# Performance work log

Measured on AMD Instinct MI355X. Metric: run time of the kernel, lower is better.

Reference implementation:

```python
"""One inference step (DEPTH = 1 layer) of a hybrid streaming encoder trunk.

Each layer: h = x; n = RMSNorm(h); z = n @ w_in (one combined input projection whose
columns are partitioned among the head groups); head group A = forgetting attention
(FoX, 8 heads x 128, per-frame causal, logit[t,s] += sum_{s<j<=t} log f_j); head group
B = S5 diagonal complex state-space layer (64 channel groups of 16, each driving a
64-dim complex state, ZOH, associative scan) followed by GELU + sigmoid-weighted GLU;
each branch output is multiplied by its own SiLU gate path; the gated branch outputs
are concatenated and sent through ONE output projection; residual add; then the
Gemma-3n style per-layer embedding: h += RMSNorm(p[i] @ w_pe) * sigmoid(h @ w_pg).
A final RMSNorm closes the trunk.

Inputs: x_prompt (BATCH, SEQ, D_MODEL), x_sample (DEC_BATCH, DEC_SEQ, D_MODEL),
p_prompt (DEPTH, BATCH, SEQ, 256), p_sample (DEPTH, DEC_BATCH, DEC_SEQ, 256),
cache_k / cache_v (DEPTH, DEC_BATCH, PAST_LEN, N_HEADS, HEAD_DIM),
cache_logf (DEPTH, DEC_BATCH, PAST_LEN, N_HEADS),
state_ssm_re / state_ssm_im (DEPTH, DEC_BATCH, N_GROUPS, STATE), then the weights.

Returns (y_prompt, y_sample,
  k_prompt (DEPTH, BATCH, SEQ, N_HEADS, HEAD_DIM), v_prompt (same),
  logf_prompt (DEPTH, BATCH, SEQ, N_HEADS),
  ssm_re_prompt, ssm_im_prompt (DEPTH, BATCH, N_GROUPS, STATE),
  k_sample (DEPTH, DEC_BATCH, DEC_SEQ, N_HEADS, HEAD_DIM), v_sample (same),
  logf_sample (DEPTH, DEC_BATCH, DEC_SEQ, N_HEADS),
  ssm_re_sample, ssm_im_sample (DEPTH, DEC_BATCH, N_GROUPS, STATE)).
"""
import math
import jax, jax.numpy as jnp
from jax import lax

D_MODEL = 2048
BATCH = 4
SEQ = 8192
DEPTH = 1
DEC_BATCH = 32
DEC_SEQ = 32
PAST_LEN = 4096

D_MIX = D_MODEL
D_ATT = D_MIX // 2
D_SSM = D_MIX - D_ATT
HEAD_DIM = 128
N_HEADS = D_ATT // HEAD_DIM
SSM_GROUP = 16
N_GROUPS = D_SSM // SSM_GROUP
STATE = 64
D_PLE = 256
Q_BLOCK = 128
EPS = 1e-6
NEG_INF = -1e30

OFF_K = D_ATT
OFF_V = 2 * D_ATT
OFF_F = 3 * D_ATT
OFF_GA = 3 * D_ATT + N_HEADS
OFF_U = 4 * D_ATT + N_HEADS
OFF_GS = OFF_U + D_SSM
D_IN = OFF_GS + D_SSM


def _rmsnorm(x, g):
    xf = x.astype(jnp.float32)
    y = xf * lax.rsqrt(jnp.mean(xf * xf, axis=-1, keepdims=True) + EPS)
    return (y * g.astype(jnp.float32)).astype(x.dtype)


def _fox_block(q, cq, qpos, k, v, ck_t, kpos):
    s = jnp.einsum('bthd,bshd->bhts', q, k, preferred_element_type=jnp.float32) * (HEAD_DIM ** -0.5)
    bias = jnp.transpose(cq.astype(jnp.float32), (0, 2, 1))[..., :, None] - ck_t[:, :, None, :]
    mask = kpos[None, :] <= qpos[:, None]
    s = jnp.where(mask, s + bias, NEG_INF)
    pr = jax.nn.softmax(s, axis=-1)
    return jnp.einsum('bhts,bshd->bthd', pr.astype(v.dtype), v)


def _fox_attention(q, cq, qpos, k, v, ck, kpos):
    b, t = q.shape[0], q.shape[1]
    ck_t = jnp.transpose(ck.astype(jnp.float32), (0, 2, 1))
    if t <= Q_BLOCK:
        return _fox_block(q, cq, qpos, k, v, ck_t, kpos)
    nb = t // Q_BLOCK
    qb = q.reshape(b, nb, Q_BLOCK, N_HEADS, HEAD_DIM).transpose(1, 0, 2, 3, 4)
    cqb = cq.reshape(b, nb, Q_BLOCK, N_HEADS).transpose(1, 0, 2, 3)
    pb = qpos.reshape(nb, Q_BLOCK)
    ob = lax.map(lambda a: _fox_block(a[0], a[1], a[2], k, v, ck_t, kpos), (qb, cqb, pb))
    return ob.transpose(1, 0, 2, 3, 4).reshape(b, t, N_HEADS, HEAD_DIM)


def _ssm_combine(left, right):
    a1, b1 = left
    a2, b2 = right
    return a1 * a2, a2 * b1 + b2


def _s5(u, h0_re, h0_im, a_re, a_im, log_dt, b_re, b_im, c_re, c_im, d_skip, w_glu):
    f32 = jnp.float32
    b, t, _ = u.shape
    ug = u.astype(f32).reshape(b, t, N_GROUPS, SSM_GROUP)
    lam = lax.complex(a_re.astype(f32), a_im.astype(f32))
    dt = jnp.exp(log_dt.astype(f32))[:, None]
    a_bar = jnp.exp(lam * dt)
    b_bar = ((a_bar - 1.0) / lam)[:, :, None] * lax.complex(b_re.astype(f32), b_im.astype(f32))
    bu = jnp.einsum('gpc,btgc->btgp', b_bar, ug.astype(jnp.complex64))
    if h0_re is not None:
        h0 = lax.complex(h0_re.astype(f32), h0_im.astype(f32))
        bu = bu.at[:, 0].add(a_bar * h0)
    a_seq = jnp.broadcast_to(a_bar, (1, t, N_GROUPS, STATE))
    _, hs = lax.associative_scan(_ssm_combine, (a_seq, bu), axis=1)
    c = lax.complex(c_re.astype(f32), c_im.astype(f32))
    y = jnp.real(jnp.einsum('gcp,btgp->btgc', c, hs)) + d_skip.astype(f32).reshape(N_GROUPS, SSM_GROUP) * ug
    y = jax.nn.gelu(y.reshape(b, t, D_SSM))
    y = y * jax.nn.sigmoid(y @ w_glu.astype(f32))
    h_last = hs[:, -1]
    return y.astype(u.dtype), jnp.real(h_last), jnp.imag(h_last)


def _layer(h, pe, past, g_in, w_in, b_f, a_re, a_im, log_dt, b_re, b_im, c_re, c_im,
           d_skip, w_glu, w_out, w_pe, g_pe, w_pg):
    bsz, t, _ = h.shape
    n = _rmsnorm(h, g_in)
    z = n @ w_in
    q, k, v, fl, ga, u, gs = jnp.split(z, [OFF_K, OFF_V, OFF_F, OFF_GA, OFF_U, OFF_GS], axis=-1)
    q = q.reshape(bsz, t, N_HEADS, HEAD_DIM)
    k = k.reshape(bsz, t, N_HEADS, HEAD_DIM)
    v = v.reshape(bsz, t, N_HEADS, HEAD_DIM)
    logf = jax.nn.log_sigmoid((fl + b_f).astype(jnp.float32))
    if past is None:
        k_all, v_all, logf_all, h0_re, h0_im = k, v, logf, None, None
        n_past = 0
    else:
        k_past, v_past, logf_past, h0_re, h0_im = past
        n_past = k_past.shape[1]
        k_all = jnp.concatenate([k_past.astype(k.dtype), k], axis=1)
        v_all = jnp.concatenate([v_past.astype(v.dtype), v], axis=1)
        logf_all = jnp.concatenate([logf_past.astype(jnp.float32), logf], axis=1)
    c_all = jnp.cumsum(logf_all, axis=1)
    kpos = jnp.arange(n_past + t)
    qpos = n_past + jnp.arange(t)
    att = _fox_attention(q, c_all[:, n_past:], qpos, k_all, v_all, c_all, kpos).reshape(bsz, t, D_ATT)
    ssm, s_re, s_im = _s5(u, h0_re, h0_im, a_re, a_im, log_dt, b_re, b_im, c_re, c_im, d_skip, w_glu)
    mixed = jnp.concatenate([att * jax.nn.silu(ga), ssm * jax.nn.silu(gs)], axis=-1)
    h = h + mixed @ w_out
    e = _rmsnorm(pe @ w_pe, g_pe)
    h = h + e * jax.nn.sigmoid(h @ w_pg)
    return h, k, v, logf, s_re, s_im


def _trunk(x, p, past, g_in, w_in, b_f, a_re, a_im, log_dt, b_re, b_im, c_re, c_im,
           d_skip, w_glu, w_out, w_pe, g_pe, w_pg, g_final):
    h = x
    ks, vs, lfs, srs, sis = [], [], [], [], []
    for i in range(DEPTH):
        lp = None if past is None else (past[0][i], past[1][i], past[2][i], past[3][i], past[4][i])
        h, k, v, lf, sr, si = _layer(h, p[i], lp, g_in[i], w_in[i], b_f[i], a_re[i], a_im[i], log_dt[i],
                                     b_re[i], b_im[i], c_re[i], c_im[i], d_skip[i], w_glu[i], w_out[i],
                                     w_pe[i], g_pe[i], w_pg[i])
        ks.append(k)
        vs.append(v)
        lfs.append(lf)
        srs.append(sr)
        sis.append(si)
    y = _rmsnorm(h, g_final)
    return y, jnp.stack(ks), jnp.stack(vs), jnp.stack(lfs), jnp.stack(srs), jnp.stack(sis)


def setup_inputs(seed: int = 0) -> dict:
    key = jax.random.key(seed)
    ks = jax.random.split(key, 32)
    nrm = jax.random.normal
    f32 = jnp.float32
    x_prompt = nrm(ks[0], (BATCH, SEQ, D_MODEL), f32)
    x_sample = nrm(ks[1], (DEC_BATCH, DEC_SEQ, D_MODEL), f32)
    p_prompt = nrm(ks[2], (DEPTH, BATCH, SEQ, D_PLE), f32)
    p_sample = nrm(ks[3], (DEPTH, DEC_BATCH, DEC_SEQ, D_PLE), f32)
    cache_k = nrm(ks[4], (DEPTH, DEC_BATCH, PAST_LEN, N_HEADS, HEAD_DIM), f32)
    cache_v = nrm(ks[5], (DEPTH, DEC_BATCH, PAST_LEN, N_HEADS, HEAD_DIM), f32)
    cache_logf = jax.nn.log_sigmoid(2.0 + nrm(ks[6], (DEPTH, DEC_BATCH, PAST_LEN, N_HEADS), f32))
    state_ssm_re = 0.1 * nrm(ks[7], (DEPTH, DEC_BATCH, N_GROUPS, STATE), f32)
    state_ssm_im = 0.1 * nrm(ks[8], (DEPTH, DEC_BATCH, N_GROUPS, STATE), f32)
    g_in = 1.0 + 0.02 * nrm(ks[9], (DEPTH, D_MODEL), f32)
    w_in = nrm(ks[10], (DEPTH, D_MODEL, D_IN), f32) * D_MODEL ** -0.5
    b_f = 2.0 + 0.1 * nrm(ks[11], (DEPTH, N_HEADS), f32)
    a_re = -0.5 + 0.01 * nrm(ks[12], (DEPTH, N_GROUPS, STATE), f32)
    a_im = math.pi * jnp.arange(STATE, dtype=f32) + 0.01 * nrm(ks[13], (DEPTH, N_GROUPS, STATE), f32)
    log_dt = jax.random.uniform(ks[14], (DEPTH, N_GROUPS), f32, math.log(1e-3), math.log(1e-1))
    b_re = nrm(ks[15], (DEPTH, N_GROUPS, STATE, SSM_GROUP), f32) * (2 * SSM_GROUP) ** -0.5
    b_im = nrm(ks[16], (DEPTH, N_GROUPS, STATE, SSM_GROUP), f32) * (2 * SSM_GROUP) ** -0.5
    c_re = nrm(ks[17], (DEPTH, N_GROUPS, SSM_GROUP, STATE), f32) * STATE ** -0.5
    c_im = nrm(ks[18], (DEPTH, N_GROUPS, SSM_GROUP, STATE), f32) * STATE ** -0.5
    d_skip = nrm(ks[19], (DEPTH, D_SSM), f32)
    w_glu = nrm(ks[20], (DEPTH, D_SSM, D_SSM), f32) * D_SSM ** -0.5
    w_out = nrm(ks[21], (DEPTH, D_MIX, D_MODEL), f32) * D_MIX ** -0.5
    w_pe = nrm(ks[22], (DEPTH, D_PLE, D_MODEL), f32) * D_PLE ** -0.5
    g_pe = 1.0 + 0.02 * nrm(ks[23], (DEPTH, D_MODEL), f32)
    w_pg = nrm(ks[24], (DEPTH, D_MODEL, D_MODEL), f32) * D_MODEL ** -0.5
    g_final = 1.0 + 0.02 * nrm(ks[25], (D_MODEL,), f32)
    return {'x_prompt': x_prompt, 'x_sample': x_sample, 'p_prompt': p_prompt, 'p_sample': p_sample,
            'cache_k': cache_k, 'cache_v': cache_v, 'cache_logf': cache_logf,
            'state_ssm_re': state_ssm_re, 'state_ssm_im': state_ssm_im,
            'g_in': g_in, 'w_in': w_in, 'b_f': b_f, 'a_re': a_re, 'a_im': a_im, 'log_dt': log_dt,
            'b_re': b_re, 'b_im': b_im, 'c_re': c_re, 'c_im': c_im, 'd_skip': d_skip, 'w_glu': w_glu,
            'w_out': w_out, 'w_pe': w_pe, 'g_pe': g_pe, 'w_pg': w_pg, 'g_final': g_final}


def reference(x_prompt, x_sample, p_prompt, p_sample, cache_k, cache_v, cache_logf,
              state_ssm_re, state_ssm_im, g_in, w_in, b_f, a_re, a_im, log_dt, b_re, b_im,
              c_re, c_im, d_skip, w_glu, w_out, w_pe, g_pe, w_pg, g_final):
    y_prompt, k_p, v_p, lf_p, sr_p, si_p = _trunk(
        x_prompt, p_prompt, None, g_in, w_in, b_f, a_re, a_im, log_dt, b_re, b_im, c_re, c_im,
        d_skip, w_glu, w_out, w_pe, g_pe, w_pg, g_final)
    y_sample, k_s, v_s, lf_s, sr_s, si_s = _trunk(
        x_sample, p_sample, (cache_k, cache_v, cache_logf, state_ssm_re, state_ssm_im),
        g_in, w_in, b_f, a_re, a_im, log_dt, b_re, b_im, c_re, c_im,
        d_skip, w_glu, w_out, w_pe, g_pe, w_pg, g_final)
    return (y_prompt, y_sample, k_p, v_p, lf_p, sr_p, si_p, k_s, v_s, lf_s, sr_s, si_s)
```

## Files before the change

### kernel.hip

```cpp
#include <hip/hip_runtime.h>
#include <cstdio>
#include <cstdint>

#ifndef MK_ONE_LAUNCH
#define MK_ONE_LAUNCH 1
#endif
#ifndef DBG_GP
#define DBG_GP 0
#endif

namespace pg8 {
#define PG8_LAS __attribute__((address_space(3)))
typedef unsigned short bf16_t;
typedef short bf16x8 __attribute__((ext_vector_type(8)));
typedef float f32x4 __attribute__((ext_vector_type(4)));
typedef unsigned u32x4 __attribute__((ext_vector_type(4)));
constexpr int BM = 256, BK = 64, HALF = 128, HTB = HALF * BK * 2  , STAGE_BYTES = 8 * HTB, NXCD = 8, WGM = 8;

__host__ __device__ __forceinline__ int lds_byte(int r, int c) { const int st = (r >> 4) * 2 + (c >> 5), rr = r & 15, cc = c & 31, ob = rr * 64 + cc * 2; return st * 1024 + (ob ^ (((ob >> 9) & 1) << 5)); }
__host__ __device__ __forceinline__ void stage_rc(int b, int& R, int& C) { const int st = b / 1024, sb = b % 1024, swz = sb ^ (((sb >> 9) & 1) << 5); R = (st >> 1) * 16 + swz / 64; C = (st & 1) * 32 + (swz % 64) / 2; }
__host__ __device__ __forceinline__ int perm32(int rho) { const int n = rho >> 4, i = rho & 15; return 8 * (i >> 2) + 4 * n + (i & 3); }

struct Unit { int pm, pn, g; };
struct Gemm { int lda, ldb, K; };

struct StaticOrder {
    const bf16_t* A; const bf16_t* Bt; size_t ta, tb;
    int nM, nN, nwg, G, c;
    __device__ void init(const bf16_t* A_, const bf16_t* Bt_, int lda, int ldb, int M, int N, int G_, int c_) { A = A_; Bt = Bt_; ta = (size_t)BM * lda * 2; tb = (size_t)BM * ldb * 2; nM = M / BM; nN = N / BM; nwg = nM * nN; G = G_; c = c_; }
    __device__ bool next(int i, Unit& u) const {
        const long L = (long)i * G + c; if (L >= nwg) return false;
        int wgid = (int)L; { const int q = nwg / NXCD, r = nwg % NXCD, xcd = wgid % NXCD, off = wgid / NXCD; wgid = (xcd < r ? xcd * (q + 1) : r * (q + 1) + (xcd - r) * q) + off; }
        const int nig = WGM * nN, gid = wgid / nig, fm = gid * WGM, gsz = (nM - fm) < WGM ? (nM - fm) : WGM;
        u.pm = fm + ((wgid % nig) % gsz); u.pn = (wgid % nig) / gsz; u.g = 0; return true;
    }
    __device__ __forceinline__ const char* a_ptr(const Unit& u) const { return (const char*)A + (size_t)u.pm * ta; }
    __device__ __forceinline__ const char* b_ptr(const Unit& u) const { return (const char*)Bt + (size_t)u.pn * tb; }
    __device__ __forceinline__ void a_ready(const Unit&) const {}
    __device__ __forceinline__ void done(const Unit&) const {}
};

__device__ __forceinline__ unsigned cvt_pk_bf16(float lo, float hi) { unsigned r; asm volatile("v_cvt_pk_bf16_f32 %0, %1, %2" : "=v"(r) : "v"(lo), "v"(hi)); return r; }
__device__ __forceinline__ float bf_lo(unsigned w) { return __uint_as_float(w << 16); }
__device__ __forceinline__ float bf_hi(unsigned w) { return __uint_as_float(w & 0xffff0000u); }
__device__ __forceinline__ float sigmoidf_(float x) { return __builtin_amdgcn_rcpf(1.0f + __builtin_amdgcn_exp2f(-1.4426950408889634f * x)); }
__device__ __forceinline__ float siluf_(float x) { return x * sigmoidf_(x); }
__device__ __forceinline__ float gelu_tanh_(float x) { const float t = 0.7978845608028654f * (x + 0.044715f * x * x * x); return x * sigmoidf_(2.0f * t); }
__device__ __forceinline__ u32x4 pack8f(const f32x4& a, const f32x4& b) { u32x4 w; w.x = cvt_pk_bf16(a[0], a[1]); w.y = cvt_pk_bf16(a[2], a[3]); w.z = cvt_pk_bf16(b[0], b[1]); w.w = cvt_pk_bf16(b[2], b[3]); return w; }

template <class Epi, class Sched, bool ALIGN_EPI = false, bool SP2 = false>
__device__ __forceinline__ void gemm_phase(PG8_LAS unsigned char* lds, const Gemm g, const Sched& S, const Epi& E) {
    const int tid = threadIdx.x, wid = __builtin_amdgcn_readfirstlane(tid >> 6), lane = tid & 63, wr = wid >> 2, wc = wid & 3, fr = lane & 15, fq = lane >> 4;
    const int K = g.K, nt = K / BK;
    unsigned voffA[2], voffB[2];
#pragma unroll
    for (int i = 0; i < 2; ++i) { int R, C; stage_rc(tid * 16 + i * 8192, R, C); const int Rb = Epi::PERM ? ((R & ~31) + perm32(R & 31)) : R;
        voffA[i] = (unsigned)(R * g.lda + C) * 2u; voffB[i] = (unsigned)(Rb * g.ldb + C) * 2u; }
    const size_t kstep = (size_t)(BK * 2);
    const size_t hstepA = (size_t)HALF * g.lda * 2, hstepB = (size_t)HALF * g.ldb * 2;
    const unsigned ldsw = (unsigned)wid * 1024u;
    const int aoff = lds_byte(wr * 64 + fr, fq * 8), boff = lds_byte(wc * 32 + fr, fq * 8);
#define PG8_SA(b, h) (((b) * 2 + (h)) * HTB)
#define PG8_SB(b, h) ((4 + (b) * 2 + (h)) * HTB)
#define PG8_STAGE(bufoff, gbase, voff) do { _Pragma("unroll") for (int _i = 0; _i < 2; ++_i) \
        __builtin_amdgcn_global_load_lds((const unsigned*)((const char*)(gbase) + (voff)[_i]), (PG8_LAS unsigned*)(lds + (bufoff) + ldsw + _i * 8192), 16, 0, 0); } while (0)
#define PG8_LDA(dst, b, h) do { _Pragma("unroll") for (int m = 0; m < 4; ++m) _Pragma("unroll") for (int k = 0; k < 2; ++k) dst[m][k] = *(const PG8_LAS bf16x8*)(lds + PG8_SA(b, h) + aoff + m * 2048 + k * 1024); } while (0)
#define PG8_LDB(dst, b, h) do { _Pragma("unroll") for (int n = 0; n < 2; ++n) _Pragma("unroll") for (int k = 0; k < 2; ++k) dst[n][k] = *(const PG8_LAS bf16x8*)(lds + PG8_SB(b, h) + boff + n * 2048 + k * 1024); } while (0)
#define PG8_MMA(ai, bj, At, Bt) do { __builtin_amdgcn_s_setprio(1); _Pragma("unroll") for (int m = 0; m < 4; ++m) _Pragma("unroll") for (int n = 0; n < 2; ++n) _Pragma("unroll") for (int k = 0; k < 2; ++k) \
        acc[ai][bj][m][n] = __builtin_amdgcn_mfma_f32_16x16x32_bf16(Bt[n][k], At[m][k], acc[ai][bj][m][n], 0, 0, 0); __builtin_amdgcn_s_setprio(0); } while (0)
#define PG8_WAIT_V(n) asm volatile("s_waitcnt vmcnt(" #n ")" ::: "memory")
#define PG8_WAIT_L(n) asm volatile("s_waitcnt lgkmcnt(" #n ")" ::: "memory")
#define PG8_BAR __builtin_amdgcn_s_barrier()
#define PG8_SCHED __builtin_amdgcn_sched_barrier(0)
    Unit cur, nxt; int ui = 0;
    if (!S.next(0, cur)) return;
    f32x4 acc[2][2][4][2];
#pragma unroll
    for (int a = 0; a < 2; ++a)
#pragma unroll
        for (int b = 0; b < 2; ++b)
#pragma unroll
            for (int m = 0; m < 4; ++m)
#pragma unroll
                for (int n = 0; n < 2; ++n) acc[a][b][m][n] = (f32x4){0.f, 0.f, 0.f, 0.f};
    bf16x8 At[4][2], B0[2][2], B1[2][2];
    const char* cA = S.a_ptr(cur); const char* cB = S.b_ptr(cur);
    S.a_ready(cur);
    if constexpr (SP2) {
        PG8_STAGE(PG8_SB(0, 0), cB, voffB); PG8_STAGE(PG8_SB(0, 1), cB + hstepB, voffB); PG8_STAGE(PG8_SA(0, 0), cA, voffA); PG8_STAGE(PG8_SA(0, 1), cA + hstepA, voffA);
        if (wr == 1) PG8_BAR;
        PG8_WAIT_V(2); PG8_BAR;
        PG8_STAGE(PG8_SB(1, 0), cB + kstep, voffB); PG8_STAGE(PG8_SA(1, 0), cA + kstep, voffA); PG8_STAGE(PG8_SB(1, 1), cB + hstepB + kstep, voffB);
        PG8_WAIT_V(6); PG8_BAR;
    } else {
        PG8_STAGE(PG8_SB(0, 0), cB, voffB); PG8_STAGE(PG8_SA(0, 0), cA, voffA); PG8_STAGE(PG8_SB(0, 1), cB + hstepB, voffB); PG8_STAGE(PG8_SA(0, 1), cA + hstepA, voffA);
        if (wr == 1) PG8_BAR;
        PG8_WAIT_V(4); PG8_BAR;
        PG8_STAGE(PG8_SB(1, 0), cB + kstep, voffB); PG8_STAGE(PG8_SA(1, 0), cA + kstep, voffA); PG8_STAGE(PG8_SB(1, 1), cB + hstepB + kstep, voffB);
        PG8_WAIT_V(6); PG8_BAR;
    }
    for (;;) {
        const bool has_next = S.next(ui + 1, nxt);
        const char* nA = has_next ? S.a_ptr(nxt) : cA; const char* nB = has_next ? S.b_ptr(nxt) : cB;
        for (int t = 0; t < nt; t += 2) {
            const bool last = (t == nt - 2);
            const char* a1 = cA + (size_t)(t + 1) * kstep;
            const char* a2 = last ? nA : cA + (size_t)(t + 2) * kstep; const char* b2 = last ? nB : cB + (size_t)(t + 2) * kstep;
            const char* a3 = a2 + kstep; const char* b3 = b2 + kstep;
            if (last && has_next) S.a_ready(nxt);
            if constexpr (SP2) {
            PG8_LDB(B0, 0, 0); PG8_LDB(B1, 0, 1); PG8_SCHED; PG8_LDA(At, 0, 0); PG8_STAGE(PG8_SA(1, 1), a1 + hstepA, voffA);
            PG8_WAIT_V(8); PG8_WAIT_L(0); PG8_BAR; PG8_MMA(0, 0, At, B0); PG8_MMA(0, 1, At, B1); PG8_BAR; PG8_SCHED;
            PG8_LDA(At, 0, 1); PG8_STAGE(PG8_SB(0, 0), b2, voffB); PG8_STAGE(PG8_SB(0, 1), b2 + hstepB, voffB); PG8_STAGE(PG8_SA(0, 0), a2, voffA);
            PG8_WAIT_V(8); PG8_WAIT_L(0); PG8_BAR; PG8_MMA(1, 0, At, B0); PG8_MMA(1, 1, At, B1); PG8_BAR; PG8_SCHED;
            PG8_LDB(B0, 1, 0); PG8_LDB(B1, 1, 1); PG8_SCHED; PG8_LDA(At, 1, 0); PG8_STAGE(PG8_SA(0, 1), a2 + hstepA, voffA);
            PG8_WAIT_V(8); PG8_WAIT_L(0); PG8_BAR; PG8_MMA(0, 0, At, B0); PG8_MMA(0, 1, At, B1); PG8_BAR; PG8_SCHED;
            PG8_LDA(At, 1, 1); PG8_STAGE(PG8_SB(1, 0), b3, voffB); PG8_STAGE(PG8_SB(1, 1), b3 + hstepB, voffB); PG8_STAGE(PG8_SA(1, 0), a3, voffA);
            PG8_WAIT_V(8); PG8_WAIT_L(0); PG8_BAR; PG8_MMA(1, 0, At, B0); PG8_MMA(1, 1, At, B1); PG8_BAR; PG8_SCHED;
            } else {
            PG8_LDB(B0, 0, 0); PG8_SCHED; PG8_LDA(At, 0, 0); PG8_STAGE(PG8_SA(1, 1), a1 + hstepA, voffA);
            PG8_WAIT_L(8); PG8_BAR; PG8_WAIT_L(0); PG8_MMA(0, 0, At, B0); PG8_BAR; PG8_SCHED;
            PG8_LDB(B1, 0, 1); PG8_STAGE(PG8_SB(0, 0), b2, voffB);
            PG8_BAR; PG8_WAIT_L(0); PG8_MMA(0, 1, At, B1); PG8_BAR;
            PG8_LDA(At, 0, 1); PG8_STAGE(PG8_SA(0, 0), a2, voffA);
            PG8_BAR; PG8_WAIT_L(0); PG8_MMA(1, 0, At, B0); PG8_BAR; PG8_SCHED;
            PG8_STAGE(PG8_SB(0, 1), b2 + hstepB, voffB);
            PG8_WAIT_V(6); PG8_BAR; PG8_MMA(1, 1, At, B1); PG8_BAR;
            PG8_LDB(B0, 1, 0); PG8_SCHED; PG8_LDA(At, 1, 0); PG8_STAGE(PG8_SA(0, 1), a2 + hstepA, voffA);
            PG8_WAIT_L(8); PG8_BAR; PG8_WAIT_L(0); PG8_MMA(0, 0, At, B0); PG8_BAR; PG8_SCHED;
            PG8_LDB(B1, 1, 1); PG8_STAGE(PG8_SB(1, 0), b3, voffB);
            PG8_BAR; PG8_WAIT_L(0); PG8_MMA(0, 1, At, B1); PG8_BAR;
            PG8_LDA(At, 1, 1); PG8_STAGE(PG8_SA(1, 0), a3, voffA);
            PG8_BAR; PG8_WAIT_L(0); PG8_MMA(1, 0, At, B0); PG8_BAR; PG8_SCHED;
            PG8_STAGE(PG8_SB(1, 1), b3 + hstepB, voffB);
            PG8_WAIT_V(6); PG8_BAR; PG8_MMA(1, 1, At, B1); PG8_BAR;
            }
        }
        if constexpr (ALIGN_EPI) { if (wr == 0) PG8_BAR; }
        if constexpr (!Epi::AFTER_DRAIN) { E(acc, cur, wr, wc, fr, fq); S.done(cur); }
        if (!has_next) break;
#pragma unroll
        for (int a = 0; a < 2; ++a)
#pragma unroll
            for (int b = 0; b < 2; ++b)
#pragma unroll
                for (int m = 0; m < 4; ++m)
#pragma unroll
                    for (int n = 0; n < 2; ++n) acc[a][b][m][n] = (f32x4){0.f, 0.f, 0.f, 0.f};
        cur = nxt; cA = nA; cB = nB; ++ui;
        if constexpr (ALIGN_EPI) { if (wr == 1) PG8_BAR; }
    }
    PG8_WAIT_V(0);
    if constexpr (!ALIGN_EPI) { if (wr == 0) PG8_BAR; }
    PG8_BAR;
    if constexpr (Epi::AFTER_DRAIN) { E.fused(acc, cur, wr, wc, fr, fq, lds, wid, lane); S.done(cur); }
#undef PG8_SA
#undef PG8_SB
#undef PG8_STAGE
#undef PG8_LDA
#undef PG8_LDB
#undef PG8_MMA
#undef PG8_WAIT_V
#undef PG8_WAIT_L
#undef PG8_BAR
#undef PG8_SCHED
}
}

namespace att {
typedef unsigned short bf16;
typedef short bf16x8 __attribute__((ext_vector_type(8)));
typedef short s16x4 __attribute__((ext_vector_type(4)));
typedef float f32x16 __attribute__((ext_vector_type(16)));
typedef float f32x4 __attribute__((ext_vector_type(4)));
typedef unsigned u32x4 __attribute__((ext_vector_type(4)));
constexpr int D = 128, NW = 8, QBLK = 32, KVBLK = 64, QB = NW * QBLK;
constexpr int QP = 1024, KP = 1024, OP = 2048, GPI = 1024;
constexpr int SHM_V = KVBLK * D * 2, SHM_K = KVBLK * D * 2;
constexpr int LDS_BYTES = 2 * SHM_V + 2 * SHM_K + NW * 64 * 4;
constexpr float SCALE = 0.08838834764831845f, THR = 8.f;
template <class A, class Bt> struct same_t { static constexpr bool v = false; };
template <class A> struct same_t<A, A> { static constexpr bool v = true; };

#define KSWZ(row, colB) ((row) * 256 + ((colB) ^ (((row) & 7) << 4)))
#define SBAR() __builtin_amdgcn_sched_barrier(0)
__device__ __forceinline__ int v_st(int k, int c) { const int kk = (k & ~0xC) | ((k & 4) << 1) | ((k & 8) >> 1); return ((kk >> 3) * 4 + (c >> 5)) * 512 + ((kk & 7) * 32 + (c & 31)) * 2; }
__device__ __forceinline__ int v_rd_base(int lane) { return ((lane & 3) << 3) | (((lane >> 2) & 3) << 6) | (((lane >> 4) & 1) << 5) | (((lane >> 5) & 1) << 8); }
constexpr int v_rd_off(int d0, int ks, int half) { return d0 * 512 + ks * 4096 + half * 2048; }
__device__ __forceinline__ int crow(int r, int hi) { return (r & 3) + 8 * (r >> 2) + 4 * hi; }
__device__ __forceinline__ unsigned cvtpk(float lo, float hi) { unsigned r; asm volatile("v_cvt_pk_bf16_f32 %0, %1, %2" : "=v"(r) : "v"(lo), "v"(hi)); return r; }
__device__ __forceinline__ bf16x8 pack8(f32x4 a, f32x4 b) { u32x4 w = {cvtpk(a[0], a[1]), cvtpk(a[2], a[3]), cvtpk(b[0], b[1]), cvtpk(b[2], b[3])}; return *reinterpret_cast<bf16x8*>(&w); }
__device__ __forceinline__ bf16x8 ld8h(const bf16* p) { return *reinterpret_cast<const bf16x8*>(p); }

__device__ __forceinline__ void mask_tile(f32x16& p0, f32x16& p1, int dq) {
    const float NEG = -__builtin_inff();
#pragma unroll
    for (int r = 0; r < 16; ++r) {
        const int c = (r & 3) + 8 * (r >> 2);
        if (dq - c < 0) p0[r] = NEG;
        if (dq - c - 32 < 0) p1[r] = NEG;
    }
}
__device__ __forceinline__ void partialSM(f32x16& p0, f32x16& p1, float& m_reg, float& mn, float& alpha) {
    float pmax = p0[0]; for (int r = 1; r < 16; ++r) pmax = fmaxf(pmax, p0[r]); for (int r = 0; r < 16; ++r) pmax = fmaxf(pmax, p1[r]);
    { auto rr = __builtin_amdgcn_permlane32_swap(__float_as_uint(pmax), __float_as_uint(pmax), false, false);
      pmax = fmaxf(__uint_as_float(rr[0]), __uint_as_float(rr[1])); }
    constexpr float C2 = 1.4426950408889634f * SCALE;
    if (__builtin_expect(__all((pmax - m_reg) * SCALE <= THR), 1)) { mn = m_reg; alpha = 1.f; }
    else { mn = fmaxf(m_reg, pmax); alpha = __builtin_amdgcn_exp2f((m_reg - mn) * C2); m_reg = mn; }
    const float mnL = -mn * C2;
    for (int r = 0; r < 16; ++r) p0[r] = fmaf(p0[r], C2, mnL); for (int r = 0; r < 16; ++r) p1[r] = fmaf(p1[r], C2, mnL);
    for (int r = 0; r < 16; ++r) p0[r] = __builtin_amdgcn_exp2f(p0[r]);
}
__device__ __forceinline__ void finishSM(f32x16& p0, f32x16& p1, float alpha, float& l_reg, bf16x8& pa0, bf16x8& pa1, bf16x8& pa2, bf16x8& pa3) {
    for (int r = 0; r < 16; ++r) p1[r] = __builtin_amdgcn_exp2f(p1[r]);
    float ps = 0; for (int r = 0; r < 16; ++r) ps += p0[r]; for (int r = 0; r < 16; ++r) ps += p1[r];
    { auto rr = __builtin_amdgcn_permlane32_swap(__float_as_uint(ps), __float_as_uint(ps), false, false);
      ps = __uint_as_float(rr[0]) + __uint_as_float(rr[1]); }
    l_reg = l_reg * alpha + ps;
#define PK4(P, B_, OUT) do { unsigned a0 = cvtpk(P[B_+0], P[B_+1]), a1 = cvtpk(P[B_+2], P[B_+3]);                          \
        unsigned b0 = cvtpk(P[B_+4], P[B_+5]), b1 = cvtpk(P[B_+6], P[B_+7]);                                             \
        auto r0 = __builtin_amdgcn_permlane32_swap(a0, b0, false, false); auto r1 = __builtin_amdgcn_permlane32_swap(a1, b1, false, false); \
        u32x4 w = {r0[0], r1[0], r0[1], r1[1]}; OUT = *reinterpret_cast<bf16x8*>(&w); } while (0)
    PK4(p0, 0, pa0); PK4(p0, 8, pa1); PK4(p1, 0, pa2); PK4(p1, 8, pa3);
#undef PK4
}
__device__ __forceinline__ void loadck(f32x16& p0, f32x16& p1, const float* CK, int off  ) { const float* ckt = CK + off;
#pragma unroll
    for (int g = 0; g < 4; ++g) { const f32x4 a = *(const f32x4*)(ckt + 8 * g), b = *(const f32x4*)(ckt + 32 + 8 * g);
        p0[4 * g] = a[0]; p0[4 * g + 1] = a[1]; p0[4 * g + 2] = a[2]; p0[4 * g + 3] = a[3];
        p1[4 * g] = b[0]; p1[4 * g + 1] = b[1]; p1[4 * g + 2] = b[2]; p1[4 * g + 3] = b[3]; }
}
template <int KB, bool SK>
__device__ __forceinline__ void qkt(f32x16& p0, f32x16& p1, const char* K_lds, int r32, int hi, const bf16x8* qr, float cqv, bool act) {
    if (SK && !act) { const float NEG = -__builtin_inff();
#pragma unroll
        for (int r = 0; r < 16; ++r) { p0[r] = NEG; p1[r] = NEG; } return; }
#pragma unroll
    for (int r = 0; r < 16; ++r) { p0[r] = cqv - p0[r]; p1[r] = cqv - p1[r]; }
    const char* kb[4];
#pragma unroll
    for (int dd = 0; dd < 4; ++dd) kb[dd] = K_lds + KB * SHM_K + KSWZ(r32, (dd * 16 + hi * 8) * 2);
#pragma unroll
    for (int d0 = 0; d0 < 8; ++d0) { const char* a = kb[d0 & 3] + (d0 >> 2) * 128;
        bf16x8 b0 = *reinterpret_cast<const bf16x8*>(a);
        bf16x8 b1 = *reinterpret_cast<const bf16x8*>(a + 32 * 256);
        p0 = __builtin_amdgcn_mfma_f32_32x32x16_bf16(b0, qr[d0], p0, 0, 0, 0);
        p1 = __builtin_amdgcn_mfma_f32_32x32x16_bf16(b1, qr[d0], p1, 0, 0, 0);
        if (d0 == 3) SBAR(); }
}
template <int VB, int ND>
__device__ __forceinline__ void pv_tile(f32x16* o, int vb0, bf16x8 pa0, bf16x8 pa1, bf16x8 pa2, bf16x8 pa3) {
#define TRRD(dst, off) asm volatile("ds_read_b64_tr_b16 %0, %1 offset:%2" : "=&v"(dst) : "v"(vb0), "i"(off) : "memory")
#define PV_D0(d0) do { s16x4 l0, l1, l2, l3, h0, h1, h2, h3; constexpr int b_ = VB * SHM_V + v_rd_off(d0, 0, 0); \
        TRRD(l0, b_); TRRD(h0, b_ + 2048); TRRD(l1, b_ + 4096); TRRD(h1, b_ + 6144); TRRD(l2, b_ + 8192); TRRD(h2, b_ + 10240); TRRD(l3, b_ + 12288); TRRD(h3, b_ + 14336); \
        asm volatile("s_waitcnt lgkmcnt(0)" ::: "memory"); SBAR();   \
        o[d0] = __builtin_amdgcn_mfma_f32_32x32x16_bf16((bf16x8){l0[0], l0[1], l0[2], l0[3], h0[0], h0[1], h0[2], h0[3]}, pa0, o[d0], 0, 0, 0);   \
        o[d0] = __builtin_amdgcn_mfma_f32_32x32x16_bf16((bf16x8){l1[0], l1[1], l1[2], l1[3], h1[0], h1[1], h1[2], h1[3]}, pa1, o[d0], 0, 0, 0);   \
        o[d0] = __builtin_amdgcn_mfma_f32_32x32x16_bf16((bf16x8){l2[0], l2[1], l2[2], l2[3], h2[0], h2[1], h2[2], h2[3]}, pa2, o[d0], 0, 0, 0);   \
        o[d0] = __builtin_amdgcn_mfma_f32_32x32x16_bf16((bf16x8){l3[0], l3[1], l3[2], l3[3], h3[0], h3[1], h3[2], h3[3]}, pa3, o[d0], 0, 0, 0); } while (0)
    PV_D0(0); if constexpr (ND == 4) { PV_D0(1); PV_D0(2); PV_D0(3); }
#undef PV_D0
#undef TRRD
}

template <class TKV> struct BlockRef { const bf16* Q; const TKV* K; const TKV* V; const TKV* Kn; const TKV* Vn; bf16* O; const bf16* G; const float* CQ; const float* CK; int np, P0, jhi; };
struct Seam { bf16x8 qr[8]; bf16x8 st_v0, st_v1, st_k0, st_k1; f32x4 sf0, sf1, sf2, sf3; };

#define TBASE(ref, base, basen, k0, half) ((F32 && (k0) >= (ref).np) ? (const char*)(basen) : (const char*)((base) + (size_t)((k0) + 32 * (half)) * KP))
#define VMW() asm volatile("s_waitcnt vmcnt(0)" ::: "memory")
#define VMWN(n) asm volatile("s_waitcnt vmcnt(%0)" :: "i"(n) : "memory")
#define SLOAD_H(ref, k0) do { S.st_v0 = *(const bf16x8*)(TBASE(ref, (ref).V, (ref).Vn, k0, 0) + rofs); S.st_v1 = *(const bf16x8*)(TBASE(ref, (ref).V, (ref).Vn, k0, 1) + rofs);              \
                              S.st_k0 = *(const bf16x8*)(TBASE(ref, (ref).K, (ref).Kn, k0, 0) + rofs); S.st_k1 = *(const bf16x8*)(TBASE(ref, (ref).K, (ref).Kn, k0, 1) + rofs); } while (0)
#define SWRITE_HK(bf) do { *(bf16x8*)(K_lds + (bf) * SHM_K + kws) = S.st_k0; *(bf16x8*)(K_lds + (bf) * SHM_K + kws + 32 * 256) = S.st_k1; } while (0)
#define SWRITE_HV(bf) do { *(bf16x8*)(V_lds + (bf) * SHM_V + vst0) = S.st_v0; *(bf16x8*)(V_lds + (bf) * SHM_V + vst0 + 8192) = S.st_v1; } while (0)
#define SWRITE_H(bf) do { SWRITE_HV(bf); SWRITE_HK(bf); } while (0)
#define SLOAD_FK(ref, k0) do { const char* r0_ = TBASE(ref, (ref).K, (ref).Kn, k0, 0) + rofs; const char* r1_ = TBASE(ref, (ref).K, (ref).Kn, k0, 1) + rofs; \
                               S.sf0 = *(const f32x4*)r0_; S.sf1 = *(const f32x4*)(r0_ + 16); S.sf2 = *(const f32x4*)r1_; S.sf3 = *(const f32x4*)(r1_ + 16); } while (0)
#define SLOAD_FV(ref, k0) do { const char* r0_ = TBASE(ref, (ref).V, (ref).Vn, k0, 0) + rofs; const char* r1_ = TBASE(ref, (ref).V, (ref).Vn, k0, 1) + rofs; \
                               S.sf0 = *(const f32x4*)r0_; S.sf1 = *(const f32x4*)(r0_ + 16); S.sf2 = *(const f32x4*)r1_; S.sf3 = *(const f32x4*)(r1_ + 16); } while (0)
#define SWRITE_KF(bf) do { *(bf16x8*)(K_lds + (bf) * SHM_K + kws) = pack8(S.sf0, S.sf1); *(bf16x8*)(K_lds + (bf) * SHM_K + kws + 32 * 256) = pack8(S.sf2, S.sf3); } while (0)
#define SWRITE_VF(bf) do { *(bf16x8*)(V_lds + (bf) * SHM_V + vst0) = pack8(S.sf0, S.sf1); *(bf16x8*)(V_lds + (bf) * SHM_V + vst0 + 8192) = pack8(S.sf2, S.sf3); } while (0)

template <class TKV, bool SOLO>
__device__ __forceinline__ void fox_prime(const BlockRef<TKV>& cur, char* lds, Seam& S) {
    constexpr bool F32 = same_t<TKV, float>::v;
    const int tid = threadIdx.x, wid = __builtin_amdgcn_readfirstlane(tid >> 6), lane = tid & 63, r32 = lane & 31, hi = lane >> 5;
    const int wq = SOLO ? 0 : wid;
    const int sr = tid >> 4, sc = (tid & 15) * 8, kws = KSWZ(sr, sc * 2); char* K_lds = lds + 2 * SHM_V;
    const unsigned rofs = (unsigned)(sr * KP + sc) * (unsigned)sizeof(TKV);
    constexpr int kb0 = 0;
#pragma unroll
    for (int d0 = 0; d0 < 8; ++d0) S.qr[d0] = ld8h(cur.Q + (size_t)(wq * QBLK + r32) * QP + d0 * 16 + hi * 8);
    if constexpr (F32) { SLOAD_FK(cur, kb0); VMW(); SWRITE_KF(0); SBAR(); SLOAD_FV(cur, kb0); }
    else { SLOAD_H(cur, kb0); VMW(); SWRITE_HK(0); }
    __syncthreads();
}
template <class TKV, bool SOLO>
__device__ __forceinline__ void fox_block(const BlockRef<TKV>& cur, const BlockRef<TKV>& nxt, char* lds, Seam& S) {
    constexpr bool F32 = same_t<TKV, float>::v;
    constexpr bool SK = false;
    const int tid = threadIdx.x, wid = __builtin_amdgcn_readfirstlane(tid >> 6), lane = tid & 63, r32 = lane & 31, hi = lane >> 5;
    const int wq = SOLO ? 0 : wid;
    constexpr bool wact = true;
    constexpr int j_lo = 0, kbn = 0;
    const int NT = cur.jhi;
    const int qlo = cur.P0 + wq * QBLK, qm = qlo + r32 - 4 * hi;
    char* V_lds = lds; char* K_lds = lds + 2 * SHM_V;
    constexpr int ND = SOLO ? 1 : 4;
    float m_reg = -1e30f, l_reg = 0; f32x16 o[ND] = {};
    const int sr = tid >> 4, sc = (tid & 15) * 8, vst0 = v_st(sr, sc), kws = KSWZ(sr, sc * 2);
    const unsigned rofs = (unsigned)(sr * KP + sc) * (unsigned)sizeof(TKV);
    const int vb0 = (int)(uintptr_t)V_lds + v_rd_base(lane) + (SOLO ? (wid & 3) * 512 : 0);
    const float cqv = cur.CQ[wq * QBLK + r32];
#define RESC(a) do { if (__any((a) < 1.f)) { for (int d_ = 0; d_ < ND; ++d_) for (int r = 0; r < 16; ++r) o[d_][r] *= (a); } } while (0)
#define KBASE(t) ((j_lo + (t)) * KVBLK)
#define MASKT(P0_, P1_, t) do { const int kb_ = KBASE(t); if (wact && kb_ + KVBLK - 1 > qlo) mask_tile(P0_, P1_, qm - kb_); } while (0)
#define LOADCK(P0_, P1_, t) do { if (wact) loadck(P0_, P1_, cur.CK, KBASE(t) + 4 * hi); } while (0)
    constexpr int NQL = 8;
#define SEAM_K0() do { VMWN(NQL); if constexpr (F32) { SWRITE_KF(0); SBAR(); SLOAD_FV(nxt, kbn); } else { SWRITE_HK(0); } SBAR(); } while (0)
    f32x16 pA0, pA1, pB0, pB1; float mnA, mnB, alA, alB; bf16x8 pa0, pa1, pa2, pa3;
    LOADCK(pA0, pA1, 0);
    if constexpr (F32) { VMW(); SWRITE_VF(0); SBAR(); } else { SWRITE_HV(0); SBAR(); }
    if (NT > 1) { if constexpr (F32) SLOAD_FK(cur, KBASE(1)); else SLOAD_H(cur, KBASE(1)); }
    SBAR(); qkt<0, SK>(pA0, pA1, K_lds, r32, hi, S.qr, cqv, wact);
    if (NT > 1) { LOADCK(pB0, pB1, 1); SBAR(); }
    if constexpr (F32) { if (NT > 1) { VMW(); SWRITE_KF(1); SBAR(); SLOAD_FV(cur, KBASE(1)); } }
    MASKT(pA0, pA1, 0); partialSM(pA0, pA1, m_reg, mnA, alA);
    if (NT > 1) { VMW(); if constexpr (F32) { SWRITE_VF(1); SBAR(); if (NT > 2) SLOAD_FK(cur, KBASE(2)); } else SWRITE_H(1); }
    __syncthreads();
#define HALF_STEP(PX0, PX1, mnX, alX, PY0, PY1, alY, t, KB, VB, SB) do {                                                      \
        SBAR(); qkt<KB, SK>(PX0, PX1, K_lds, r32, hi, S.qr, cqv, wact);                                                       \
        finishSM(PY0, PY1, alY, l_reg, pa0, pa1, pa2, pa3); SBAR();                                                           \
        if ((t) + 1 < NT) { if constexpr (F32) { VMW(); SWRITE_KF(SB); SBAR(); SLOAD_FV(cur, KBASE((t) + 1)); }               \
                            else { SLOAD_H(cur, KBASE((t) + 1)); } SBAR(); LOADCK(PY0, PY1, (t) + 1); SBAR(); }               \
        pv_tile<VB, ND>(o, vb0, pa0, pa1, pa2, pa3); MASKT(PX0, PX1, (t)); partialSM(PX0, PX1, m_reg, mnX, alX);        \
        __syncthreads();                                                                                                      \
        if ((t) + 1 < NT) { VMW(); if constexpr (F32) { SWRITE_VF(SB); SBAR(); if ((t) + 2 < NT) SLOAD_FK(cur, KBASE((t) + 2)); } \
                            else { SWRITE_H(SB); } }                                                                          \
        RESC(alX); __syncthreads(); } while (0)
    for (int t = 1; t + 1 < NT; t += 2) {
        HALF_STEP(pB0, pB1, mnB, alB, pA0, pA1, alA, t, 1, 0, 0);
        HALF_STEP(pA0, pA1, mnA, alA, pB0, pB1, alB, t + 1, 0, 1, 1);
    }
    const bool even = (NT & 1) == 0;
    if (even) { SBAR(); qkt<1, SK>(pB0, pB1, K_lds, r32, hi, S.qr, cqv, wact); SBAR(); }
    if constexpr (F32) { SLOAD_FK(nxt, kbn); SBAR(); } else { SLOAD_H(nxt, kbn); SBAR(); }
    { const int wqn = SOLO ? 0 : wid;
#pragma unroll
      for (int d0 = 0; d0 < 8; ++d0) S.qr[d0] = ld8h(nxt.Q + (size_t)(wqn * QBLK + r32) * QP + d0 * 16 + hi * 8); }
    SBAR();
    finishSM(pA0, pA1, alA, l_reg, pa0, pa1, pa2, pa3); SBAR();
    pv_tile<0, ND>(o, vb0, pa0, pa1, pa2, pa3);
    if (even) { MASKT(pB0, pB1, NT - 1); partialSM(pB0, pB1, m_reg, mnB, alB); __syncthreads(); RESC(alB);
        finishSM(pB0, pB1, alB, l_reg, pa0, pa1, pa2, pa3); SBAR(); pv_tile<1, ND>(o, vb0, pa0, pa1, pa2, pa3); }
    SBAR(); SEAM_K0();
    if (!SOLO || wid < 4) {
        const float inv = __builtin_amdgcn_rcpf(l_reg);
        const int cb = SOLO ? (wid & 3) * 32 : 0;
        bf16* Ow = cur.O + (size_t)(wq * QBLK + r32) * OP + 4 * hi + cb; const bf16* Gw = cur.G + (size_t)(wq * QBLK + r32) * GPI + 4 * hi + cb;
#pragma unroll
        for (int d0 = 0; d0 < ND; ++d0) {
#pragma unroll
            for (int g = 0; g < 4; ++g) { const uint2 gt = *(const uint2*)(Gw + d0 * 32 + 8 * g);
                uint2 w; w.x = cvtpk(o[d0][4 * g] * inv * __uint_as_float(gt.x << 16), o[d0][4 * g + 1] * inv * __uint_as_float(gt.x & 0xffff0000u));
                w.y = cvtpk(o[d0][4 * g + 2] * inv * __uint_as_float(gt.y << 16), o[d0][4 * g + 3] * inv * __uint_as_float(gt.y & 0xffff0000u));
                *(uint2*)(Ow + d0 * 32 + 8 * g) = w; }
            asm volatile("" ::: "memory"); }
    }
    __syncthreads();
#undef RESC
#undef KBASE
#undef MASKT
#undef LOADCK
#undef SEAM_K0
#undef HALF_STEP
}
#undef TBASE
#undef VMW
#undef VMWN
#undef SLOAD_H
#undef SWRITE_HK
#undef SWRITE_HV
#undef SWRITE_H
#undef SLOAD_FK
#undef SLOAD_FV
#undef SWRITE_KF
#undef SWRITE_VF
}

constexpr int DM = 2048, NB = 4, SEQ = 8192, DECB = 32, DECS = 32, PAST = 4096, NH = 8, HD = 128, DATT = 1024, DSSM = 1024, NG = 64, NST = 64, DPLE = 256;
constexpr int MP = NB * SEQ, MS = DECB * DECS, MT = MP + MS;
constexpr int DIN = 6152, OFF_F = 3072;
constexpr int NIN = 6144;
constexpr int CHUNK = 32, NCH = MT / CHUNK, UHROWS = NCH, UHLD = 640;
constexpr int NSSM_ITEMS = NG * 5;
constexpr int CSLD = 4160;
constexpr float EPS = 1e-6f;
constexpr size_t O_YP = 0, O_YS = O_YP + (size_t)MP * DM, O_KP = O_YS + (size_t)MS * DM, O_VP = O_KP + (size_t)MP * DATT, O_LFP = O_VP + (size_t)MP * DATT,
                 O_SRP = O_LFP + (size_t)MP * NH, O_SIP = O_SRP + NB * NG * NST, O_KS = O_SIP + NB * NG * NST, O_VS = O_KS + (size_t)MS * DATT, O_LFS = O_VS + (size_t)MS * DATT,
                 O_SRS = O_LFS + (size_t)MS * NH, O_SIS = O_SRS + DECB * NG * NST, O_END = O_SIS + DECB * NG * NST;
constexpr size_t MiB = 1u << 20;
constexpr size_t WS_CTL = 0, CTL_ZERO_BYTES = 1 * MiB;
constexpr size_t WS_WIN_T = 1 * MiB, WS_WGLU_T = 25 * MiB, WS_WOUT_T = 27 * MiB, WS_WPE_T = 35 * MiB, WS_WPG_T = 36 * MiB;
constexpr size_t WS_MW_T = 44 * MiB, WS_BP_T = 84 * MiB, WS_A32 = 100 * MiB, WS_LOGF = 101 * MiB, WS_CP = 103 * MiB, WS_CS = 104 * MiB;
constexpr size_t WS_ESS = 109 * MiB, WS_H2SS = 114 * MiB, WS_RSTDE = 119 * MiB;
constexpr size_t WS_XN = 120 * MiB, WS_PB = 252 * MiB, WS_Q = 270 * MiB, WS_K = 336 * MiB, WS_V = 402 * MiB, WS_SGA = 468 * MiB, WS_SGS = 534 * MiB;
constexpr size_t WS_UH = 600 * MiB, WS_SBUF = 684 * MiB, WS_YACT = 724 * MiB, WS_MIXED = 790 * MiB, WS_HB = 922 * MiB, WS_E = 1054 * MiB, WS_QSS = 1186 * MiB, WS_KSS = 1191 * MiB, WS_END = 1196 * MiB;
constexpr size_t WS_GP = 1200 * MiB;
static_assert(WS_LOGF + (size_t)MT * 8 * 4 <= WS_CP && WS_CS + (size_t)DECB * NH * CSLD * 4 <= WS_ESS && WS_ESS + (size_t)MT * 32 * 4 <= WS_H2SS && WS_H2SS + (size_t)MT * 32 * 4 <= WS_RSTDE, "ws map a");
static_assert(WS_XN + (size_t)MT * DM * 2 <= WS_PB && WS_PB + (size_t)MT * DPLE * 2 <= WS_Q && WS_Q + (size_t)MT * DATT * 2 <= WS_K && WS_UH + (size_t)(NG * UHROWS + 256) * UHLD * 2 <= WS_SBUF, "ws map b");
static_assert(WS_SBUF + (size_t)NSSM_ITEMS * 256 * 128 * 4 <= WS_YACT && WS_YACT + (size_t)MT * DSSM * 2 <= WS_MIXED && WS_MIXED + (size_t)MT * DM * 2 <= WS_HB && WS_E + (size_t)MT * DM * 2 <= WS_QSS && WS_QSS + (size_t)MT * 32 * 4 <= WS_KSS && WS_KSS + (size_t)MT * 32 * 4 <= WS_END, "ws map c");
constexpr int CW_TMO = 0, CW_BAR = 4096;

constexpr int NWAVES = 8, NTHR = 512;
constexpr int RING_OFF = 0, RING_BYTES = 131072, LDSCTL_OFF = RING_BYTES, MISC_OFF = LDSCTL_OFF + 320, LDS_BYTES = 147456;

#define GAS __attribute__((address_space(1)))
#define LAS __attribute__((address_space(3)))
typedef unsigned short bf16;
typedef unsigned v4u __attribute__((ext_vector_type(4)));
typedef unsigned v2u __attribute__((ext_vector_type(2)));
typedef float f32x4 __attribute__((ext_vector_type(4)));
typedef float f32x2 __attribute__((ext_vector_type(2)));
#define LDS_WAIT() asm volatile("s_waitcnt lgkmcnt(0)" ::: "memory")
#define VM_WAIT() asm volatile("s_waitcnt vmcnt(0)" ::: "memory")
__device__ __forceinline__ unsigned f2bf(float f) { unsigned u = __builtin_bit_cast(unsigned, f); return (u + 0x7fffu + ((u >> 16) & 1u)) >> 16; }
__device__ __forceinline__ unsigned pk2(float lo, float hi) { return f2bf(lo) | (f2bf(hi) << 16); }
__device__ __forceinline__ float wave_sum(float v) {
#pragma unroll
    for (int o = 1; o < 64; o <<= 1) v += __shfl_xor(v, o);
    return v;
}

#define XB_TMO      128
#define XB_XCNT(j)  (256  + 64 * (j))
#define XB_XSUB(j)  (1280 + 64 * (j))
#define XB_XGEN(j)  (2304 + 64 * (j))
#define XB_TOP      3328
#define XB_TOPGEN   3392
#define XCD_BAR_WORDS 3456
#define XB_SPIN_CAP (1u << 22)
__device__ __forceinline__ unsigned xb_ld(unsigned* p)              { return __hip_atomic_load(p, __ATOMIC_RELAXED, __HIP_MEMORY_SCOPE_AGENT); }
__device__ __forceinline__ unsigned xb_add(unsigned* p, unsigned v) { return __hip_atomic_fetch_add(p, v, __ATOMIC_RELAXED, __HIP_MEMORY_SCOPE_AGENT); }
__device__ __forceinline__ unsigned xb_xcc_id() { return (unsigned)__builtin_amdgcn_s_getreg((3 << 11) | 20) & 0xFu; }
#define XB_SPIN(cond, bar) do { unsigned _sp = 0; while (cond) { __builtin_amdgcn_s_sleep(1); \
    if ((++_sp & 255u) == 0u) { if (xb_ld(&(bar)[XB_TMO])) break; if (_sp > XB_SPIN_CAP) { atomicAdd(&(bar)[XB_TMO], 1u); break; } } } } while (0)
struct XcdBarrier { unsigned* bar; unsigned x; volatile LAS unsigned* st; };
__device__ __forceinline__ XcdBarrier xcd_barrier_post(unsigned* bar, volatile LAS unsigned* st) {
    XcdBarrier b; b.bar = bar; b.x = xb_xcc_id(); b.st = st;
    if (threadIdx.x == 0) (void)xb_add(&bar[XB_XCNT(b.x)], 1u);
    return b;
}
__device__ __forceinline__ void xcd_barrier_complete(unsigned* bar, unsigned x, unsigned& nloc, unsigned& nx) {
    const unsigned G = gridDim.x * gridDim.y * gridDim.z;
    unsigned sum, cnt, mine, sp = 0u;
    for (;;) {
        sum = 0u; cnt = 0u; mine = 0u;
#pragma unroll
        for (unsigned j = 0; j < 16; ++j) { const unsigned c = xb_ld(&bar[XB_XCNT(j)]); sum += c; cnt += (c > 0u) ? 1u : 0u; mine = (j == x) ? c : mine; }
        if (sum == G) break;
        __builtin_amdgcn_s_sleep(1);
        if ((++sp & 255u) == 0u) { if (xb_ld(&bar[XB_TMO])) break; if (sp > XB_SPIN_CAP) { atomicAdd(&bar[XB_TMO], 1u); break; } }
    }
    nloc = mine > 0u ? mine : 1u; nx = cnt > 0u ? cnt : 1u;
}
__device__ __forceinline__ void xcd_barrier(const XcdBarrier& b) {
    asm volatile("s_waitcnt vmcnt(0)" ::: "memory");
    __syncthreads();
    if (threadIdx.x == 0) {
        unsigned* bar = b.bar;
        __builtin_amdgcn_s_waitcnt(0);
        unsigned nloc = b.st[0], nx = b.st[1];
        if (nloc == 0u) { xcd_barrier_complete(bar, b.x, nloc, nx); b.st[0] = nloc; b.st[1] = nx; }
        const unsigned old = xb_add(&bar[XB_XSUB(b.x)], 1u);
        const unsigned gen = old / nloc;
        if (old + 1u == (gen + 1u) * nloc) {
            __builtin_amdgcn_fence(__ATOMIC_RELEASE, "agent");
            asm volatile("s_waitcnt vmcnt(0)" ::: "memory");
            const unsigned og = xb_add(&bar[XB_TOP], 1u);
            const unsigned tg = og / nx;
            if (og + 1u == (tg + 1u) * nx) xb_add(&bar[XB_TOPGEN], 1u);
            else XB_SPIN(xb_ld(&bar[XB_TOPGEN]) == tg, bar);
            __builtin_amdgcn_fence(__ATOMIC_ACQUIRE, "agent");
            xb_add(&bar[XB_XGEN(b.x)], 1u);
            asm volatile("s_waitcnt vmcnt(0)" ::: "memory");
        } else {
            XB_SPIN(xb_ld(&bar[XB_XGEN(b.x)]) == gen, bar);
            __builtin_amdgcn_fence(__ATOMIC_ACQUIRE, "agent");
            asm volatile("s_waitcnt vmcnt(0)" ::: "memory");
        }
    }
    __syncthreads();
}

enum { I_XP = 0, I_XS, I_PP, I_PS, I_CK, I_CV, I_CLF, I_SRE, I_SIM, I_GIN, I_WIN, I_BF, I_ARE, I_AIM, I_LDT, I_BRE, I_BIM, I_CRE, I_CIM, I_DSK, I_WGLU, I_WOUT, I_WPE, I_GPE, I_WPG, I_GFIN, N_IN };
struct Args { const float* in[N_IN]; float* out; unsigned char* ws; int ph_lo, ph_hi; };
typedef const __attribute__((address_space(4))) Args* KArgs;
__device__ __forceinline__ KArgs launder_kernarg() { KArgs p = (KArgs)__builtin_amdgcn_kernarg_segment_ptr(); asm volatile("" : "+s"(p)); return p; }

using pg8::Unit; using pg8::BM; using pg8::HALF; using pg8::cvt_pk_bf16; using pg8::pack8f; using pg8::bf_lo; using pg8::bf_hi; using pg8::sigmoidf_; using pg8::siluf_; using pg8::gelu_tanh_;
#define EPI_ARGS const f32x4 (&acc)[2][2][4][2], const Unit& u, int wr, int wc, int fr, int fq
struct EpiInProj { static constexpr bool PERM = true, AFTER_DRAIN = false;
    bf16 *Q, *K, *V, *SGA, *SGS, *UH; float *kp, *vp, *ks, *vs; float *QSS, *KSS;
    __device__ __forceinline__ void operator()(EPI_ARGS) const {
        const int seg = u.pn >> 2, csb = (u.pn & 3) * 256 + wc * 32 + 8 * fq, row0 = u.pm * BM + wr * 64 + fr;
        if (seg == 0 || seg == 3 || seg == 5) {
            bf16* dst = seg == 0 ? Q : (seg == 3 ? SGA : SGS);
#pragma unroll
            for (int ai = 0; ai < 2; ++ai)
#pragma unroll
                for (int m = 0; m < 4; ++m) { bf16* rowp = dst + (size_t)(row0 + ai * HALF + m * 16) * 1024 + csb;
#pragma unroll
                    for (int bj = 0; bj < 2; ++bj) { f32x4 v0 = acc[ai][bj][m][0], v1 = acc[ai][bj][m][1];
                        if (seg != 0) { for (int i = 0; i < 4; ++i) { v0[i] = siluf_(v0[i]); v1[i] = siluf_(v1[i]); } }
                        else { float ss = (v0[0] * v0[0] + v0[1] * v0[1]) + (v0[2] * v0[2] + v0[3] * v0[3]) + (v1[0] * v1[0] + v1[1] * v1[1]) + (v1[2] * v1[2] + v1[3] * v1[3]);
                            ss += __shfl_xor(ss, 16); ss += __shfl_xor(ss, 32);
                            if (fq == 0) QSS[((size_t)(row0 + ai * HALF + m * 16) * 8 + (u.pn & 3) * 2 + bj) * 4 + wc] = ss; }
                        *(v4u*)(rowp + bj * HALF) = pack8f(v0, v1); } }
        } else if (seg == 1 || seg == 2) {
            bf16* dst = seg == 1 ? K : V; float* o32 = u.pm < MP / BM ? (seg == 1 ? kp : vp) : (seg == 1 ? ks : vs) - (size_t)MP * 1024;
#pragma unroll
            for (int ai = 0; ai < 2; ++ai)
#pragma unroll
                for (int m = 0; m < 4; ++m) { const size_t ro = (size_t)(row0 + ai * HALF + m * 16) * 1024 + csb;
#pragma unroll
                    for (int bj = 0; bj < 2; ++bj) { const f32x4 v0 = acc[ai][bj][m][0], v1 = acc[ai][bj][m][1];
                        if (seg == 1) { float ss = (v0[0] * v0[0] + v0[1] * v0[1]) + (v0[2] * v0[2] + v0[3] * v0[3]) + (v1[0] * v1[0] + v1[1] * v1[1]) + (v1[2] * v1[2] + v1[3] * v1[3]);
                            ss += __shfl_xor(ss, 16); ss += __shfl_xor(ss, 32);
                            if (fq == 0) KSS[((size_t)(row0 + ai * HALF + m * 16) * 8 + (u.pn & 3) * 2 + bj) * 4 + wc] = ss; }
                        *(v4u*)(dst + ro + bj * HALF) = pack8f(v0, v1); *(f32x4*)(o32 + ro + bj * HALF) = v0; *(f32x4*)(o32 + ro + bj * HALF + 4) = v1; } }
        } else {
#pragma unroll
            for (int ai = 0; ai < 2; ++ai)
#pragma unroll
                for (int m = 0; m < 4; ++m) { const int row = row0 + ai * HALF + m * 16, chunk = row >> 5, s = row & 31;
#pragma unroll
                    for (int bj = 0; bj < 2; ++bj) { const int cs = csb + bj * HALF, g = cs >> 4, c0 = cs & 15;
                        *(v4u*)(UH + ((size_t)g * UHROWS + chunk) * UHLD + s * 16 + c0) = pack8f(acc[ai][bj][m][0], acc[ai][bj][m][1]); } }
        }
    }
};
struct EpiPle { static constexpr bool PERM = true, AFTER_DRAIN = false;
    bf16* E; float* ESS;
    __device__ __forceinline__ void operator()(EPI_ARGS) const {
        const int col0 = u.pn * BM + wc * 32 + 8 * fq, row0 = u.pm * BM + wr * 64 + fr;
#pragma unroll
        for (int ai = 0; ai < 2; ++ai)
#pragma unroll
            for (int m = 0; m < 4; ++m) { const int row = row0 + ai * HALF + m * 16; float ss = 0.f;
#pragma unroll
                for (int bj = 0; bj < 2; ++bj) { const f32x4 v0 = acc[ai][bj][m][0], v1 = acc[ai][bj][m][1];
                    ss += (v0[0] * v0[0] + v0[1] * v0[1]) + (v0[2] * v0[2] + v0[3] * v0[3]) + (v1[0] * v1[0] + v1[1] * v1[1]) + (v1[2] * v1[2] + v1[3] * v1[3]);
                    *(v4u*)(E + (size_t)row * DM + col0 + bj * HALF) = pack8f(v0, v1); }
                ss += __shfl_xor(ss, 16); ss += __shfl_xor(ss, 32);
                if (fq == 0) ESS[(size_t)row * 32 + u.pn * 4 + wc] = ss; }
    }
};
struct EpiGlu { static constexpr bool PERM = true, AFTER_DRAIN = false;
    const bf16 *YACT, *SGS; bf16* MIXED;
    __device__ __forceinline__ void operator()(EPI_ARGS) const {
        const int col0 = u.pn * BM + wc * 32 + 8 * fq, row0 = u.pm * BM + wr * 64 + fr;
#pragma unroll
        for (int ai = 0; ai < 2; ++ai)
#pragma unroll
            for (int m = 0; m < 4; ++m) { const int row = row0 + ai * HALF + m * 16;
#pragma unroll
                for (int bj = 0; bj < 2; ++bj) { const size_t o = (size_t)row * 1024 + col0 + bj * HALF;
                    const v4u ya = *(const v4u*)(YACT + o), sg = *(const v4u*)(SGS + o); f32x4 v0 = acc[ai][bj][m][0], v1 = acc[ai][bj][m][1];
                    v0[0] = bf_lo(ya.x) * sigmoidf_(v0[0]) * bf_lo(sg.x); v0[1] = bf_hi(ya.x) * sigmoidf_(v0[1]) * bf_hi(sg.x);
                    v0[2] = bf_lo(ya.y) * sigmoidf_(v0[2]) * bf_lo(sg.y); v0[3] = bf_hi(ya.y) * sigmoidf_(v0[3]) * bf_hi(sg.y);
                    v1[0] = bf_lo(ya.z) * sigmoidf_(v1[0]) * bf_lo(sg.z); v1[1] = bf_hi(ya.z) * sigmoidf_(v1[1]) * bf_hi(sg.z);
                    v1[2] = bf_lo(ya.w) * sigmoidf_(v1[2]) * bf_lo(sg.w); v1[3] = bf_hi(ya.w) * sigmoidf_(v1[3]) * bf_hi(sg.w);
                    *(v4u*)(MIXED + (size_t)row * DM + 1024 + col0 + bj * HALF) = pack8f(v0, v1); } }
    }
};
struct EpiOut { static constexpr bool PERM = true, AFTER_DRAIN = false;
    const float *xp, *xs; bf16* HB;
    __device__ __forceinline__ void operator()(EPI_ARGS) const {
        const int col0 = u.pn * BM + wc * 32 + 8 * fq, row0 = u.pm * BM + wr * 64 + fr;
        const float* xb = u.pm < MP / BM ? xp : xs - (size_t)MP * DM;
#pragma unroll
        for (int ai = 0; ai < 2; ++ai)
#pragma unroll
            for (int m = 0; m < 4; ++m) { const int row = row0 + ai * HALF + m * 16;
#pragma unroll
                for (int bj = 0; bj < 2; ++bj) { const size_t o = (size_t)row * DM + col0 + bj * HALF;
                    const f32x4 v0 = acc[ai][bj][m][0] + *(const f32x4*)(xb + o), v1 = acc[ai][bj][m][1] + *(const f32x4*)(xb + o + 4);
                    *(v4u*)(HB + o) = pack8f(v0, v1); } }
    }
};
struct EpiPg { static constexpr bool PERM = true, AFTER_DRAIN = false;
    const bf16* HB; bf16* H2B; const bf16* E; const float *RSTDE, *gpe; float* H2SS;
    __device__ __forceinline__ void operator()(EPI_ARGS) const {
        const int col0 = u.pn * BM + wc * 32 + 8 * fq, row0 = u.pm * BM + wr * 64 + fr;
        f32x4 gp[2][2];
#pragma unroll
        for (int bj = 0; bj < 2; ++bj) { gp[bj][0] = *(const f32x4*)(gpe + col0 + bj * HALF); gp[bj][1] = *(const f32x4*)(gpe + col0 + bj * HALF + 4); }
#pragma unroll
        for (int ai = 0; ai < 2; ++ai)
#pragma unroll
            for (int m = 0; m < 4; ++m) { const int row = row0 + ai * HALF + m * 16; const float rs = RSTDE[row]; float ss = 0.f;
#pragma unroll
                for (int bj = 0; bj < 2; ++bj) { const size_t o = (size_t)row * DM + col0 + bj * HALF;
                    const v4u e = *(const v4u*)(E + o), hh = *(const v4u*)(HB + o); const f32x4 a0 = acc[ai][bj][m][0], a1 = acc[ai][bj][m][1];
                    f32x4 v0, v1;
                    v0[0] = bf_lo(hh.x) + bf_lo(e.x) * rs * gp[bj][0][0] * sigmoidf_(a0[0]); v0[1] = bf_hi(hh.x) + bf_hi(e.x) * rs * gp[bj][0][1] * sigmoidf_(a0[1]);
                    v0[2] = bf_lo(hh.y) + bf_lo(e.y) * rs * gp[bj][0][2] * sigmoidf_(a0[2]); v0[3] = bf_hi(hh.y) + bf_hi(e.y) * rs * gp[bj][0][3] * sigmoidf_(a0[3]);
                    v1[0] = bf_lo(hh.z) + bf_lo(e.z) * rs * gp[bj][1][0] * sigmoidf_(a1[0]); v1[1] = bf_hi(hh.z) + bf_hi(e.z) * rs * gp[bj][1][1] * sigmoidf_(a1[1]);
                    v1[2] = bf_lo(hh.w) + bf_lo(e.w) * rs * gp[bj][1][2] * sigmoidf_(a1[2]); v1[3] = bf_hi(hh.w) + bf_hi(e.w) * rs * gp[bj][1][3] * sigmoidf_(a1[3]);
                    ss += (v0[0] * v0[0] + v0[1] * v0[1]) + (v0[2] * v0[2] + v0[3] * v0[3]) + (v1[0] * v1[0] + v1[1] * v1[1]) + (v1[2] * v1[2] + v1[3] * v1[3]);
                    *(v4u*)(H2B + o) = pack8f(v0, v1); }
                ss += __shfl_xor(ss, 16); ss += __shfl_xor(ss, 32);
                if (fq == 0) H2SS[(size_t)row * 32 + u.pn * 4 + wc] = ss; }
    }
};
struct EpiSsmS { static constexpr bool PERM = false, AFTER_DRAIN = false;
    float* SBUF;
    __device__ __forceinline__ void operator()(EPI_ARGS) const {
        float* base = SBUF + (size_t)(u.g * 5 + u.pm) * 256 * 128; const int col0 = wc * 32 + 4 * fq, row0 = wr * 64 + fr;
#pragma unroll
        for (int ai = 0; ai < 2; ++ai)
#pragma unroll
            for (int m = 0; m < 4; ++m)
#pragma unroll
                for (int n = 0; n < 2; ++n) *(f32x4*)(base + (size_t)(row0 + ai * HALF + m * 16) * 128 + col0 + n * 16) = acc[ai][0][m][n];
    }
};
struct EpiSsmY { static constexpr bool PERM = true, AFTER_DRAIN = false;
    bf16* YACT;
    __device__ __forceinline__ void operator()(EPI_ARGS) const {
        const int n0 = u.pn * BM + wc * 32 + 8 * fq, row0 = wr * 64 + fr;
#pragma unroll
        for (int ai = 0; ai < 2; ++ai)
#pragma unroll
            for (int m = 0; m < 4; ++m) { const int r = row0 + ai * HALF + m * 16;
                if (u.pm < 4 || r < DECB) {
#pragma unroll
                    for (int bj = 0; bj < 2; ++bj) { const int n = n0 + bj * HALF, s = n >> 4, c0 = n & 15; const int tok = (u.pm < 4 ? u.pm * SEQ : MP) + r * CHUNK + s;
                        f32x4 v0 = acc[ai][bj][m][0], v1 = acc[ai][bj][m][1];
                        for (int i = 0; i < 4; ++i) { v0[i] = gelu_tanh_(v0[i]); v1[i] = gelu_tanh_(v1[i]); }
                        *(v4u*)(YACT + (size_t)tok * DSSM + u.g * 16 + c0) = pack8f(v0, v1); } } }
    }
};
struct SsmSched { const bf16* UH; const bf16* Bt; size_t bgrp, btile; int it0, it1, nit, upi;
    __device__ bool next(int i, Unit& u) const { if (i >= nit * upi) return false; const int li = i / upi, item = li == 0 ? it0 : it1; u.g = item / 5; u.pm = item % 5; u.pn = i % upi; return true; }
    __device__ __forceinline__ const char* a_ptr(const Unit& u) const { return (const char*)(UH + ((size_t)u.g * UHROWS + (size_t)u.pm * 256) * UHLD); }
    __device__ __forceinline__ const char* b_ptr(const Unit& u) const { return (const char*)Bt + (size_t)u.g * bgrp + (size_t)u.pn * btile; }
    __device__ __forceinline__ void a_ready(const Unit&) const {}
    __device__ __forceinline__ void done(const Unit&) const {}
};

__device__ __forceinline__ void p0_transpose_item(const float* W, int ldw, int src_col0, bf16* WT, int K, int dst_row0, int k0, LAS float* scr, int lane) {
#pragma unroll 8
    for (int i = 0; i < 32; ++i) { const int kk = 2 * i + (lane >> 5); scr[kk * 33 + (lane & 31)] = W[(size_t)(k0 + kk) * ldw + src_col0 + (lane & 31)]; }
    LDS_WAIT(); asm volatile("" ::: "memory");
    const int c = lane & 7;
#pragma unroll
    for (int j = 0; j < 4; ++j) { const int n = (lane >> 3) + 8 * j; const LAS float* s = scr + (8 * c) * 33 + n;
        v4u o; o.x = pk2(s[0 * 33], s[1 * 33]); o.y = pk2(s[2 * 33], s[3 * 33]); o.z = pk2(s[4 * 33], s[5 * 33]); o.w = pk2(s[6 * 33], s[7 * 33]);
        *(GAS v4u*)(WT + (size_t)(dst_row0 + n) * K + k0 + 8 * c) = o; }
    LDS_WAIT(); asm volatile("" ::: "memory");
}
__device__ __forceinline__ void ssm_tables(KArgs a, LAS unsigned char* lds, int g) {
    const int tid = threadIdx.x;
    LAS float* bbr = (LAS float*)lds;
    LAS float* bbi = bbr + 1024;
    LAS float* Cr = bbi + 1024;
    LAS float* Ci = Cr + 1024;
    LAS float* apr = Ci + 1024;
    LAS float* api = apr + 33 * 64;
    LAS float* Kc = api + 33 * 64;
    if (tid < 64) { const int p = tid;
        const double dt = exp((double)a->in[I_LDT][g]);
        const double ar = a->in[I_ARE][g * 64 + p], ai = a->in[I_AIM][g * 64 + p];
        const double mag = exp(ar * dt), ang = ai * dt; const double abr = mag * cos(ang), abi = mag * sin(ang);
        const double nr = abr - 1.0, ni = abi, den = ar * ar + ai * ai; const double cr = (nr * ar + ni * ai) / den, ci = (ni * ar - nr * ai) / den;
        for (int c = 0; c < 16; ++c) { const double br = a->in[I_BRE][(size_t)(g * 64 + p) * 16 + c], bi = a->in[I_BIM][(size_t)(g * 64 + p) * 16 + c];
            bbr[p * 16 + c] = (float)(cr * br - ci * bi); bbi[p * 16 + c] = (float)(cr * bi + ci * br); }
        double pr = 1.0, pi = 0.0;
        for (int t = 0; t <= 32; ++t) { apr[t * 64 + p] = (float)pr; api[t * 64 + p] = (float)pi; const double nr2 = pr * abr - pi * abi, ni2 = pr * abi + pi * abr; pr = nr2; pi = ni2; }
        float* A32 = (float*)(a->ws + WS_A32); A32[(g * 64 + p) * 2] = apr[32 * 64 + p]; A32[(g * 64 + p) * 2 + 1] = api[32 * 64 + p];
    }
    for (int e = tid; e < 1024; e += NTHR) { Cr[e] = a->in[I_CRE][(size_t)g * 1024 + e]; Ci[e] = a->in[I_CIM][(size_t)g * 1024 + e]; }
    __syncthreads();
    for (int e = tid; e < 8192; e += NTHR) { const int t = e >> 8, c = (e >> 4) & 15, c2 = e & 15; float sum = 0.f;
        for (int p = 0; p < 64; ++p) { const float car = Cr[c * 64 + p] * apr[t * 64 + p] - Ci[c * 64 + p] * api[t * 64 + p], cai = Cr[c * 64 + p] * api[t * 64 + p] + Ci[c * 64 + p] * apr[t * 64 + p];
            sum += car * bbr[p * 16 + c2] - cai * bbi[p * 16 + c2]; }
        if (t == 0 && c == c2) sum += a->in[I_DSK][g * 16 + c];
        Kc[e] = sum; }
    __syncthreads();
    bf16* MW = (bf16*)(a->ws + WS_MW_T) + (size_t)g * 512 * UHLD;
    for (int idx = tid; idx < 512 * 80; idx += NTHR) { const int n = idx / 80, k0 = (idx % 80) * 8, s = n >> 4, c = n & 15; float v[8];
        if (k0 < 512) { const int s2 = k0 >> 4, c0 = k0 & 15;
#pragma unroll
            for (int j = 0; j < 8; ++j) v[j] = s2 <= s ? Kc[((s - s2) * 16 + c) * 16 + c0 + j] : 0.f;
        } else if (k0 < 576) {
#pragma unroll
            for (int j = 0; j < 8; ++j) { const int p = k0 - 512 + j; v[j] = Cr[c * 64 + p] * apr[(s + 1) * 64 + p] - Ci[c * 64 + p] * api[(s + 1) * 64 + p]; }
        } else {
#pragma unroll
            for (int j = 0; j < 8; ++j) { const int p = k0 - 576 + j; v[j] = -(Cr[c * 64 + p] * api[(s + 1) * 64 + p] + Ci[c * 64 + p] * apr[(s + 1) * 64 + p]); }
        }
        v4u o; o.x = pk2(v[0], v[1]); o.y = pk2(v[2], v[3]); o.z = pk2(v[4], v[5]); o.w = pk2(v[6], v[7]);
        *(GAS v4u*)(MW + (size_t)n * UHLD + k0) = o; }
    bf16* BP = (bf16*)(a->ws + WS_BP_T) + (size_t)g * 256 * 512;
    for (int idx = tid; idx < 256 * 64; idx += NTHR) { const int n = idx >> 6, k0 = (idx & 63) * 8, s2 = k0 >> 4, c0 = k0 & 15; float v[8];
#pragma unroll
        for (int j = 0; j < 8; ++j) {
            if (n < 64) v[j] = apr[(31 - s2) * 64 + n] * bbr[n * 16 + c0 + j] - api[(31 - s2) * 64 + n] * bbi[n * 16 + c0 + j];
            else if (n < 128) { const int p = n - 64; v[j] = apr[(31 - s2) * 64 + p] * bbi[p * 16 + c0 + j] + api[(31 - s2) * 64 + p] * bbr[p * 16 + c0 + j]; }
            else v[j] = 0.f; }
        v4u o; o.x = pk2(v[0], v[1]); o.y = pk2(v[2], v[3]); o.z = pk2(v[4], v[5]); o.w = pk2(v[6], v[7]);
        *(GAS v4u*)(BP + (size_t)n * 512 + k0) = o; }
    __syncthreads();
}
__device__ __forceinline__ float log_sigmoid_(float z) { return z >= 0.f ? -log1pf(expf(-z)) : z - log1pf(expf(z)); }
__device__ __forceinline__ void phase0(KArgs a, LAS unsigned char* lds) {
    const int tid = threadIdx.x, lane = tid & 63, wave = __builtin_amdgcn_readfirstlane(tid >> 6);
    const int gw = blockIdx.x * NWAVES + wave, NGW = gridDim.x * NWAVES;
    if (blockIdx.x < NG) ssm_tables(a, lds, blockIdx.x);
    { LAS float* scr = (LAS float*)(lds + wave * 16384);
      constexpr int I_IN = 32 * 192, I_GLU = 16 * 32, I_OUT = 32 * 64, I_PE = 4 * 64, I_PG = 32 * 64, NITEMS = I_IN + I_GLU + I_OUT + I_PE + I_PG;
      for (int it = gw; it < NITEMS; it += NGW) { int r = it;
          if (r < I_IN) { const int kb = r / 192, nb = r % 192; p0_transpose_item(a->in[I_WIN], DIN, 32 * nb + (nb >= 96 ? 8 : 0), (bf16*)(a->ws + WS_WIN_T), DM, 32 * nb, 64 * kb, scr, lane); continue; } r -= I_IN;
          if (r < I_GLU) { const int kb = r / 32, nb = r % 32; p0_transpose_item(a->in[I_WGLU], DSSM, 32 * nb, (bf16*)(a->ws + WS_WGLU_T), DSSM, 32 * nb, 64 * kb, scr, lane); continue; } r -= I_GLU;
          if (r < I_OUT) { const int kb = r / 64, nb = r % 64; p0_transpose_item(a->in[I_WOUT], DM, 32 * nb, (bf16*)(a->ws + WS_WOUT_T), DM, 32 * nb, 64 * kb, scr, lane); continue; } r -= I_OUT;
          if (r < I_PE) { const int kb = r / 64, nb = r % 64; p0_transpose_item(a->in[I_WPE], DM, 32 * nb, (bf16*)(a->ws + WS_WPE_T), DPLE, 32 * nb, 64 * kb, scr, lane); continue; } r -= I_PE;
          { const int kb = r / 64, nb = r % 64; p0_transpose_item(a->in[I_WPG], DM, 32 * nb, (bf16*)(a->ws + WS_WPG_T), DM, 32 * nb, 64 * kb, scr, lane); } } }
    __syncthreads();
    LAS float* wfT = (LAS float*)lds;
    for (int e = tid; e < DM * NH; e += NTHR) { const int k = e >> 3, h = e & 7; wfT[h * DM + k] = a->in[I_WIN][(size_t)k * DIN + OFF_F + h]; }
    __syncthreads();
    f32x4 gi[8];
#pragma unroll
    for (int j = 0; j < 8; ++j) gi[j] = *(const f32x4*)(a->in[I_GIN] + 256 * j + 4 * lane);
    const float bfh = a->in[I_BF][lane & 7];
    float* LOGF = (float*)(a->ws + WS_LOGF);
    for (int row = gw; row < MT; row += NGW) {
        const bool pr = row < MP;
        const float* xr = pr ? a->in[I_XP] + (size_t)row * DM : a->in[I_XS] + (size_t)(row - MP) * DM;
        f32x4 v[8]; float ss = 0.f;
#pragma unroll
        for (int j = 0; j < 8; ++j) { v[j] = *(const f32x4*)(xr + 256 * j + 4 * lane); ss += (v[j][0] * v[j][0] + v[j][1] * v[j][1]) + (v[j][2] * v[j][2] + v[j][3] * v[j][3]); }
        const float rstd = 1.0f / sqrtf(wave_sum(ss) * (1.0f / DM) + EPS);
        bf16* xo = (bf16*)(a->ws + WS_XN) + (size_t)row * DM;
#pragma unroll
        for (int j = 0; j < 8; ++j) { v[j] = v[j] * rstd * gi[j]; v2u w; w.x = pk2(v[j][0], v[j][1]); w.y = pk2(v[j][2], v[j][3]); *(GAS v2u*)(xo + 256 * j + 4 * lane) = w; }
        float mine = 0.f;
#pragma unroll 1
        for (int h = 0; h < 8; ++h) { float s = 0.f;
#pragma unroll
            for (int j = 0; j < 8; ++j) { const f32x4 w = *(const LAS f32x4*)(wfT + h * DM + 256 * j + 4 * lane); s += (v[j][0] * w[0] + v[j][1] * w[1]) + (v[j][2] * w[2] + v[j][3] * w[3]); }
            s = wave_sum(s); mine = (lane & 7) == h ? s : mine; }
        if (lane < 8) { const float lf = log_sigmoid_(mine + bfh); LOGF[(size_t)row * 8 + lane] = lf;
            (pr ? a->out + O_LFP + (size_t)row * 8 : a->out + O_LFS + (size_t)(row - MP) * 8)[lane] = lf; }
        const float* prow = pr ? a->in[I_PP] + (size_t)row * DPLE : a->in[I_PS] + (size_t)(row - MP) * DPLE;
        const f32x4 pv = *(const f32x4*)(prow + 4 * lane); v2u w; w.x = pk2(pv[0], pv[1]); w.y = pk2(pv[2], pv[3]);
        *(GAS v2u*)((bf16*)(a->ws + WS_PB) + (size_t)row * DPLE + 4 * lane) = w;
    }
}
__device__ __forceinline__ void forget_cumsum(KArgs a, LAS unsigned char* lds) {
    const int bid = blockIdx.x, tid = threadIdx.x;
    if (bid < NB + DECB) {
        LAS double* sseg = (LAS double*)lds;
        const int h = tid & 7, seg = tid >> 3; const float* LOGF = (const float*)(a->ws + WS_LOGF);
        const bool pr = bid < NB; const int b = pr ? bid : bid - NB, n = pr ? SEQ : PAST + DECS, L = pr ? 128 : 65;
        const float* s0 = pr ? LOGF + (size_t)b * SEQ * 8 + h : a->in[I_CLF] + (size_t)b * PAST * 8 + h;
        const float* s1 = LOGF + ((size_t)MP + (size_t)b * DECS) * 8 + h;
        const int n0 = pr ? SEQ : PAST;
        float* out = pr ? (float*)(a->ws + WS_CP) + (size_t)(b * NH + h) * SEQ : (float*)(a->ws + WS_CS) + (size_t)(b * NH + h) * CSLD;
        const int t0 = seg * L, t1 = (t0 + L < n) ? t0 + L : n;
        double s = 0.0;
        for (int t = t0; t < t1; ++t) s += (double)(t < n0 ? s0[(size_t)t * 8] : s1[(size_t)(t - n0) * 8]);
        sseg[seg * 8 + h] = s; __syncthreads();
        double pre = 0.0; for (int j = 0; j < seg; ++j) pre += sseg[j * 8 + h];
        for (int t = t0; t < t1; ++t) { pre += (double)(t < n0 ? s0[(size_t)t * 8] : s1[(size_t)(t - n0) * 8]); out[t] = (float)(pre * 11.313708498984761); }
        if (!pr && seg == 63) { const float last = (float)(pre * 11.313708498984761); for (int t = n; t < CSLD; ++t) out[t] = last; }
        __syncthreads();
    }
}
__device__ __forceinline__ void ssm_scan(KArgs a, int item, int lane) {
    const int g = item / 5, u = item % 5, p = lane;
    const float* S = (const float*)(a->ws + WS_SBUF) + (size_t)item * 256 * 128;
    bf16* UH = (bf16*)(a->ws + WS_UH) + ((size_t)g * UHROWS + (size_t)u * 256) * UHLD;
    const float a32r = ((const float*)(a->ws + WS_A32))[(g * 64 + p) * 2], a32i = ((const float*)(a->ws + WS_A32))[(g * 64 + p) * 2 + 1];
    if (u < 4) {
        float hr = 0.f, hi = 0.f;
        for (int j = 0; j < 256; ++j) {
            UH[(size_t)j * UHLD + 512 + p] = (bf16)f2bf(hr); UH[(size_t)j * UHLD + 576 + p] = (bf16)f2bf(hi);
            const float sr = S[j * 128 + p], si = S[j * 128 + 64 + p];
            const float nr = a32r * hr - a32i * hi + sr, ni = a32r * hi + a32i * hr + si; hr = nr; hi = ni; }
        a->out[O_SRP + (size_t)(u * NG + g) * NST + p] = hr; a->out[O_SIP + (size_t)(u * NG + g) * NST + p] = hi;
    } else {
        for (int j = 0; j < DECB; ++j) {
            const float hr = a->in[I_SRE][(size_t)(j * NG + g) * NST + p], hi = a->in[I_SIM][(size_t)(j * NG + g) * NST + p];
            UH[(size_t)j * UHLD + 512 + p] = (bf16)f2bf(hr); UH[(size_t)j * UHLD + 576 + p] = (bf16)f2bf(hi);
            const float sr = S[j * 128 + p], si = S[j * 128 + 64 + p];
            a->out[O_SRS + (size_t)(j * NG + g) * NST + p] = a32r * hr - a32i * hi + sr; a->out[O_SIS + (size_t)(j * NG + g) * NST + p] = a32r * hi + a32i * hr + si; }
    }
}
constexpr float PRUNE_T = 36.0f;
__device__ __forceinline__ float dpp_max_step(float v, const int ctrl_sel) {
    int x = __float_as_int(v), y;
    if (ctrl_sel == 0) y = __builtin_amdgcn_update_dpp(x, x, 0xB1, 0xF, 0xF, false);
    else if (ctrl_sel == 1) y = __builtin_amdgcn_update_dpp(x, x, 0x4E, 0xF, 0xF, false);
    else if (ctrl_sel == 2) y = __builtin_amdgcn_update_dpp(x, x, 0x141, 0xF, 0xF, false);
    else y = __builtin_amdgcn_update_dpp(x, x, 0x140, 0xF, 0xF, false);
    return fmaxf(v, __int_as_float(y));
}
__device__ __forceinline__ float block_max(float v, LAS float* red, int lane, int wave) {
    v = dpp_max_step(v, 0); v = dpp_max_step(v, 1); v = dpp_max_step(v, 2); v = dpp_max_step(v, 3);
    const float w = fmaxf(fmaxf(__int_as_float(__builtin_amdgcn_readlane(__float_as_int(v), 0)), __int_as_float(__builtin_amdgcn_readlane(__float_as_int(v), 16))),
                          fmaxf(__int_as_float(__builtin_amdgcn_readlane(__float_as_int(v), 32)), __int_as_float(__builtin_amdgcn_readlane(__float_as_int(v), 48))));
    __syncthreads(); if (lane == 0) red[wave] = w; __syncthreads();
    float m = red[0];
#pragma unroll
    for (int k = 1; k < NWAVES; ++k) m = fmaxf(m, red[k]);
    return __uint_as_float(__builtin_amdgcn_readfirstlane(__float_as_uint(m)));
}
__device__ __forceinline__ float fox_kmax2(KArgs a, int bh, LAS float* red, int tid) {
    asm volatile("" : "+v"(tid));
    const int b = bh >> 3, h = bh & 7; const float* KSS = (const float*)(a->ws + WS_KSS); float m = 0.f;
    for (int t = tid; t < SEQ; t += NTHR) { const f32x4 v = *(const f32x4*)(KSS + ((size_t)(b * SEQ + t) * 8 + h) * 4); m = fmaxf(m, (v[0] + v[1]) + (v[2] + v[3])); }
    return block_max(m, red, tid & 63, tid >> 6);
}
__device__ __forceinline__ int fox_jlo(KArgs a, int bh, int qb, float kmax2, LAS float* red, int tid) {
    asm volatile("" : "+v"(tid));
    const int b = bh >> 3, h = bh & 7, P0 = qb * 256; const float* QSS = (const float*)(a->ws + WS_QSS); float q2 = 0.f;
    if (tid < 256) { const f32x4 v = *(const f32x4*)(QSS + ((size_t)(b * SEQ + P0 + tid) * 8 + h) * 4); q2 = (v[0] + v[1]) + (v[2] + v[3]); }
    const float qmax2 = block_max(q2, red, tid & 63, tid >> 6);
    const float B = sqrtf(qmax2 * kmax2) * att::SCALE * 1.02f;
    const float thr = (PRUNE_T + 2.0f * B) * 11.313708498984761f;
    const float* cp = (const float*)(a->ws + WS_CP) + (size_t)(b * NH + h) * SEQ;
    const bool skip = tid < 4 * qb && cp[64 * tid + 63] - cp[P0] > thr;
    const float cnt = (float)__popcll(__ballot(skip));
    __syncthreads(); if ((tid & 63) == 0) red[8 + (tid >> 6)] = cnt; __syncthreads();
    return __builtin_amdgcn_readfirstlane((int)(red[8] + red[9]));
}
__device__ __forceinline__ att::BlockRef<att::bf16> prompt_ref(KArgs a, int bh, int qb, int jlo) {
    const int b = bh >> 3, h = bh & 7; att::BlockRef<att::bf16> r;
    const size_t row0 = (size_t)b * SEQ + (size_t)qb * 256, key0 = (size_t)b * SEQ + (size_t)jlo * 64;
    r.Q = (const bf16*)(a->ws + WS_Q) + row0 * 1024 + h * HD; r.K = (const bf16*)(a->ws + WS_K) + key0 * 1024 + h * HD; r.V = (const bf16*)(a->ws + WS_V) + key0 * 1024 + h * HD;
    r.Kn = r.K; r.Vn = r.V; r.O = (bf16*)(a->ws + WS_MIXED) + row0 * DM + h * HD; r.G = (const bf16*)(a->ws + WS_SGA) + row0 * 1024 + h * HD;
    const float* cp = (const float*)(a->ws + WS_CP) + (size_t)(b * NH + h) * SEQ;
    r.CK = cp + jlo * 64; r.CQ = cp + qb * 256; r.np = 0x7fffffff; r.P0 = qb * 256 - jlo * 64; r.jhi = 4 * qb + 4 - jlo;
    return r;
}
__device__ __forceinline__ att::BlockRef<float> sample_ref(KArgs a, int bh) {
    const int b = bh >> 3, h = bh & 7; att::BlockRef<float> r;
    const size_t row0 = (size_t)MP + (size_t)b * DECS;
    r.Q = (const bf16*)(a->ws + WS_Q) + row0 * 1024 + h * HD; r.K = a->in[I_CK] + (size_t)b * PAST * 1024 + h * HD; r.V = a->in[I_CV] + (size_t)b * PAST * 1024 + h * HD;
    r.Kn = a->out + O_KS + (size_t)b * DECS * 1024 + h * HD; r.Vn = a->out + O_VS + (size_t)b * DECS * 1024 + h * HD;
    r.O = (bf16*)(a->ws + WS_MIXED) + row0 * DM + h * HD; r.G = (const bf16*)(a->ws + WS_SGA) + row0 * 1024 + h * HD;
    r.CK = (const float*)(a->ws + WS_CS) + (size_t)(b * NH + h) * CSLD; r.CQ = r.CK + PAST; r.np = PAST; r.P0 = PAST; r.jhi = (PAST + 64) / 64;
    return r;
}

__global__ void __launch_bounds__(NTHR, 2) fox_s5_fwd(Args args) {
    extern __shared__ __attribute__((aligned(16))) unsigned char lds_raw[];
    LAS unsigned char* lds = (LAS unsigned char*)lds_raw;
    const int G = gridDim.x, bid = blockIdx.x;
#define THREAD_IDS() int tid = threadIdx.x; asm volatile("" : "+v"(tid)); const int lane = tid & 63, wave = __builtin_amdgcn_readfirstlane(tid >> 6); (void)lane; (void)wave
    { THREAD_IDS(); for (int u = tid; u < (LDS_BYTES - LDSCTL_OFF) / 4; u += NTHR) ((LAS unsigned*)(lds + LDSCTL_OFF))[u] = 0u; }
    __syncthreads();
#if MK_ONE_LAUNCH
    XcdBarrier bar = xcd_barrier_post((unsigned*)(args.ws + WS_CTL) + CW_BAR, (volatile LAS unsigned*)(lds + MISC_OFF) + 8);
#define GRID_BAR() xcd_barrier(bar)
#else
#define GRID_BAR() do {} while (0)
#endif
    const int lo = args.ph_lo, hi = args.ph_hi;
#ifdef ONLY_PH
#define IN(k) ((k) == ONLY_PH && lo <= (k) && (k) < hi)
#else
#define IN(k) (lo <= (k) && (k) < hi)
#endif
#define BOTH(k) (IN(k) && IN((k) + 1))

    if (IN(0)) { KArgs A = launder_kernarg(); unsigned char* ws = A->ws; (void)ws; phase0(A, lds); if (BOTH(0)) GRID_BAR(); }

    if (IN(1)) { KArgs A = launder_kernarg(); unsigned char* ws = A->ws; (void)ws;
        forget_cumsum(A, lds);
        { pg8::Gemm g{DM, DM, DM}; pg8::StaticOrder S; S.init((const bf16*)(ws + WS_XN), (const bf16*)(ws + WS_WIN_T), DM, DM, MT, NIN, G, bid);
          EpiInProj E{(bf16*)(ws + WS_Q), (bf16*)(ws + WS_K), (bf16*)(ws + WS_V), (bf16*)(ws + WS_SGA), (bf16*)(ws + WS_SGS), (bf16*)(ws + WS_UH),
                      A->out + O_KP, A->out + O_VP, A->out + O_KS, A->out + O_VS, (float*)(ws + WS_QSS), (float*)(ws + WS_KSS)};
          pg8::gemm_phase<EpiInProj, pg8::StaticOrder, true, true>(lds + RING_OFF, g, S, E); }
        { pg8::Gemm g{DPLE, DPLE, DPLE}; pg8::StaticOrder S; S.init((const bf16*)(ws + WS_PB), (const bf16*)(ws + WS_WPE_T), DPLE, DPLE, MT, DM, G, bid);
          EpiPle E{(bf16*)(ws + WS_E), (float*)(ws + WS_ESS)};
          pg8::gemm_phase<EpiPle, pg8::StaticOrder, true, true>(lds + RING_OFF, g, S, E); }
        if (BOTH(1)) GRID_BAR();
    }

    if (IN(2)) { KArgs A = launder_kernarg(); unsigned char* ws = A->ws; (void)ws; THREAD_IDS();
#ifndef NO_SSM
        { const int it0 = bid, it1 = bid + G, nit = it0 < NSSM_ITEMS ? (it1 < NSSM_ITEMS ? 2 : 1) : 0;
          if (nit > 0) {
            { pg8::Gemm g{UHLD, 512, 512}; SsmSched S{(const bf16*)(ws + WS_UH), (const bf16*)(ws + WS_BP_T), (size_t)256 * 512 * 2, 0, it0, it1, nit, 1};
              EpiSsmS E{(float*)(ws + WS_SBUF)};
              pg8::gemm_phase<EpiSsmS, SsmSched, false, true>(lds + RING_OFF, g, S, E); }
            VM_WAIT(); __syncthreads();
            if (wave < nit) ssm_scan(A, wave == 0 ? it0 : it1, lane);
            VM_WAIT(); __syncthreads();
            { pg8::Gemm g{UHLD, UHLD, UHLD}; SsmSched S{(const bf16*)(ws + WS_UH), (const bf16*)(ws + WS_MW_T), (size_t)512 * UHLD * 2, (size_t)256 * UHLD * 2, it0, it1, nit, 2};
              EpiSsmY E{(bf16*)(ws + WS_YACT)};
              pg8::gemm_phase<EpiSsmY, SsmSched, false, true>(lds + RING_OFF, g, S, E); }
          } }
#endif
        __syncthreads();
#ifndef NO_PATT
        { att::Seam S; int L = bid; LAS float* red = (LAS float*)(lds + RING_OFF + 65536);
          if (L < 512) {
            int pass = 0; float km2 = fox_kmax2(A, L >> 4, red, tid);
            att::BlockRef<att::bf16> cur = prompt_ref(A, L >> 4, L & 15, fox_jlo(A, L >> 4, L & 15, km2, red, tid));
            att::fox_prime<att::bf16, false>(cur, (char*)lds_raw + RING_OFF, S);
            for (;;) {
                int Ln = L, passn = pass + 1; if (pass == 1) { passn = 0; Ln = L + G; }
                const bool last = Ln >= 512;
                const int qbn = passn == 0 ? (Ln & 15) : 31 - (Ln & 15); int jn = 0;
                if (!last) { if (passn == 0) km2 = fox_kmax2(A, Ln >> 4, red, tid); jn = fox_jlo(A, Ln >> 4, qbn, km2, red, tid); }
                const att::BlockRef<att::bf16> nxt = last ? cur : prompt_ref(A, Ln >> 4, qbn, jn);
                att::fox_block<att::bf16, false>(cur, nxt, (char*)lds_raw + RING_OFF, S);
                if (last) break;
                cur = nxt; L = Ln; pass = passn;
            } } }
#endif
        __syncthreads();
#ifndef NO_SATT
        { att::Seam S;
          for (int L = bid; L < DECB * NH; L += G) {
            const att::BlockRef<float> cur = sample_ref(A, L);
            att::fox_prime<float, true>(cur, (char*)lds_raw + RING_OFF, S);
            att::fox_block<float, true>(cur, cur, (char*)lds_raw + RING_OFF, S);
            VM_WAIT(); __syncthreads();
          } }
#endif
        if (BOTH(2)) GRID_BAR();
    }

    if (IN(3)) { KArgs A = launder_kernarg(); unsigned char* ws = A->ws; (void)ws; THREAD_IDS();
        { const int rpb = (MT + G - 1) / G; const int row = bid * rpb + tid;
          if (tid < rpb && row < MT) { const f32x4* p = (const f32x4*)((const float*)(ws + WS_ESS) + (size_t)row * 32); float ss = 0.f;
#pragma unroll
              for (int j = 0; j < 8; ++j) { const f32x4 v = p[j]; ss += (v[0] + v[1]) + (v[2] + v[3]); }
              ((float*)(ws + WS_RSTDE))[row] = 1.0f / sqrtf(ss * (1.0f / DM) + EPS); } }
        { pg8::Gemm g{DSSM, DSSM, DSSM}; pg8::StaticOrder S; S.init((const bf16*)(ws + WS_YACT), (const bf16*)(ws + WS_WGLU_T), DSSM, DSSM, MT, DSSM, G, bid);
          EpiGlu E{(const bf16*)(ws + WS_YACT), (const bf16*)(ws + WS_SGS), (bf16*)(ws + WS_MIXED)};
          pg8::gemm_phase<EpiGlu, pg8::StaticOrder, true, true>(lds + RING_OFF, g, S, E); }
        if (BOTH(3)) GRID_BAR();
    }

    if (IN(4)) { KArgs A = launder_kernarg(); unsigned char* ws = A->ws; (void)ws;
        { pg8::Gemm g{DM, DM, DM}; pg8::StaticOrder S; S.init((const bf16*)(ws + WS_MIXED), (const bf16*)(ws + WS_WOUT_T), DM, DM, MT, DM, G, bid);
          EpiOut E{A->in[I_XP], A->in[I_XS], (bf16*)(ws + WS_HB)};
          pg8::gemm_phase<EpiOut, pg8::StaticOrder, true, true>(lds + RING_OFF, g, S, E); }
        if (BOTH(4)) GRID_BAR();
    }

    if (IN(5)) { KArgs A = launder_kernarg(); unsigned char* ws = A->ws; (void)ws;
        { pg8::Gemm g{DM, DM, DM}; pg8::StaticOrder S; S.init((const bf16*)(ws + WS_HB), (const bf16*)(ws + WS_WPG_T), DM, DM, MT, DM, G, bid);
          EpiPg E{(const bf16*)(ws + WS_HB), (bf16*)(ws + WS_MIXED)  , (const bf16*)(ws + WS_E), (const float*)(ws + WS_RSTDE), A->in[I_GPE], (float*)(ws + WS_H2SS)};
          pg8::gemm_phase<EpiPg, pg8::StaticOrder, true, true>(lds + RING_OFF, g, S, E); }
        if (BOTH(5)) GRID_BAR();
    }

    if (IN(6)) { KArgs A = launder_kernarg(); unsigned char* ws = A->ws; (void)ws; THREAD_IDS();
        const int gw = bid * NWAVES + wave, NGW = G * NWAVES;
        f32x4 gf[8];
#pragma unroll
        for (int j = 0; j < 8; ++j) gf[j] = *(const f32x4*)(A->in[I_GFIN] + 512 * (j >> 1) + 8 * lane + 4 * (j & 1));
        for (int row = gw; row < MT; row += NGW) {
            float ss = lane < 32 ? ((const float*)(ws + WS_H2SS))[(size_t)row * 32 + lane] : 0.f;
            const float rstd = 1.0f / sqrtf(wave_sum(ss) * (1.0f / DM) + EPS);
            float* yr = row < MP ? A->out + O_YP + (size_t)row * DM : A->out + O_YS + (size_t)(row - MP) * DM;
            const bf16* hr = (const bf16*)(ws + WS_MIXED) + (size_t)row * DM;
#pragma unroll
            for (int j = 0; j < 4; ++j) { const v4u w = *(const v4u*)(hr + 512 * j + 8 * lane);
                f32x4 v0, v1; v0[0] = bf_lo(w.x); v0[1] = bf_hi(w.x); v0[2] = bf_lo(w.y); v0[3] = bf_hi(w.y); v1[0] = bf_lo(w.z); v1[1] = bf_hi(w.z); v1[2] = bf_lo(w.w); v1[3] = bf_hi(w.w);
                *(f32x4*)(yr + 512 * j + 8 * lane) = v0 * rstd * gf[2 * j]; *(f32x4*)(yr + 512 * j + 8 * lane + 4) = v1 * rstd * gf[2 * j + 1]; }
        }
    }
#undef IN
#undef BOTH
}
constexpr int NPHASE = 7;

extern "C" void kernel_launch(void* const* d_in, const int* in_sizes, int n_in, void* d_out, int out_size, void* d_ws, size_t ws_size, hipStream_t stream) {
    static int grid = 0;
    if (grid == 0) {
        if (n_in != N_IN || in_sizes[0] != MP * DM || (size_t)out_size != O_END || ws_size < WS_END) {
            fprintf(stderr, "kernel_launch: unexpected shapes (n_in %d, in0 %d, out %d, ws %zu); nothing launched\n", n_in, n_in > 0 ? in_sizes[0] : -1, out_size, ws_size); grid = -1; return; }
        int dev = 0, cus = 0, per_cu = 0;
        if (hipGetDevice(&dev) != hipSuccess || hipDeviceGetAttribute(&cus, hipDeviceAttributeMultiprocessorCount, dev) != hipSuccess) { grid = -1; return; }
        if (hipFuncSetAttribute((const void*)fox_s5_fwd, hipFuncAttributeMaxDynamicSharedMemorySize, LDS_BYTES) != hipSuccess) { fprintf(stderr, "kernel_launch: hipFuncSetAttribute failed\n"); grid = -1; return; }
        if (hipOccupancyMaxActiveBlocksPerMultiprocessor(&per_cu, (const void*)fox_s5_fwd, NTHR, LDS_BYTES) != hipSuccess || per_cu < 1)
            fprintf(stderr, "kernel_launch: note: occupancy query reports %d workgroups per CU\n", per_cu);
        (void)hipGetLastError();
        grid = cus;
    }
    if (grid < 0) return;
    (void)hipMemsetAsync((char*)d_ws + WS_CTL, 0, CTL_ZERO_BYTES, stream);
    Args a{};
    for (int i = 0; i < N_IN; ++i) a.in[i] = (const float*)d_in[i];
    a.out = (float*)d_out; a.ws = (unsigned char*)d_ws;
#if MK_ONE_LAUNCH
    a.ph_lo = 0; a.ph_hi = NPHASE;
    hipLaunchKernelGGL(fox_s5_fwd, dim3(grid), dim3(NTHR), LDS_BYTES, stream, a);
#else
    for (int ph = 0; ph < NPHASE; ++ph) { a.ph_lo = ph; a.ph_hi = ph + 1; hipLaunchKernelGGL(fox_s5_fwd, dim3(grid), dim3(NTHR), LDS_BYTES, stream, a);
#ifdef PROBE_REP
        if (ph == PROBE_REP) { const int r0 = PROBE_REP >= 5 ? 4 : PROBE_REP;
            for (int p2 = r0; p2 <= PROBE_REP; ++p2) { a.ph_lo = p2; a.ph_hi = p2 + 1; hipLaunchKernelGGL(fox_s5_fwd, dim3(grid), dim3(NTHR), LDS_BYTES, stream, a); } }
#endif
    }
#endif
}
```

Before: 2.627 ms.

## Prune sample-attention cache tiles, pipeline f32 KV loads, and batch epilogue loads

Sample attention gets a pruning bound. A pass over the cache keys records per-head key norms, and the leading 64-key tiles whose cumulative forget-gate decay makes their contribution negligible are skipped. The decode path now prefetches K and V f32 tiles one step ahead into separate registers instead of waiting on each load, and in SOLO mode only four waves do the math. The GLU, output and PLE epilogues and the gate loads issue all their global loads before computing. Sample attention is interleaved before or after the SSM and prompt-attention work depending on block id, to balance load. The risks are more register pressure and an approximation whose correctness depends on the pruning threshold.

```diff
diff --git a/kernel.hip b/kernel.hip
--- a/kernel.hip
+++ b/kernel.hip
@@ -40,7 +40,7 @@
     __device__ __forceinline__ void done(const Unit&) const {}
 };
 
-__device__ __forceinline__ unsigned cvt_pk_bf16(float lo, float hi) { unsigned r; asm volatile("v_cvt_pk_bf16_f32 %0, %1, %2" : "=v"(r) : "v"(lo), "v"(hi)); return r; }
+__device__ __forceinline__ unsigned cvt_pk_bf16(float lo, float hi) { unsigned r; asm("v_cvt_pk_bf16_f32 %0, %1, %2" : "=v"(r) : "v"(lo), "v"(hi)); return r; }
 __device__ __forceinline__ float bf_lo(unsigned w) { return __uint_as_float(w << 16); }
 __device__ __forceinline__ float bf_hi(unsigned w) { return __uint_as_float(w & 0xffff0000u); }
 __device__ __forceinline__ float sigmoidf_(float x) { return __builtin_amdgcn_rcpf(1.0f + __builtin_amdgcn_exp2f(-1.4426950408889634f * x)); }
@@ -265,7 +265,7 @@
 }
 
 template <class TKV> struct BlockRef { const bf16* Q; const TKV* K; const TKV* V; const TKV* Kn; const TKV* Vn; bf16* O; const bf16* G; const float* CQ; const float* CK; int np, P0, jhi; };
-struct Seam { bf16x8 qr[8]; bf16x8 st_v0, st_v1, st_k0, st_k1; f32x4 sf0, sf1, sf2, sf3; };
+struct Seam { bf16x8 qr[8]; bf16x8 st_v0, st_v1, st_k0, st_k1; f32x4 sf0, sf1, sf2, sf3, sv0, sv1, sv2, sv3; };
 
 #define TBASE(ref, base, basen, k0, half) ((F32 && (k0) >= (ref).np) ? (const char*)(basen) : (const char*)((base) + (size_t)((k0) + 32 * (half)) * KP))
 #define VMW() asm volatile("s_waitcnt vmcnt(0)" ::: "memory")
@@ -278,31 +278,33 @@
 #define SLOAD_FK(ref, k0) do { const char* r0_ = TBASE(ref, (ref).K, (ref).Kn, k0, 0) + rofs; const char* r1_ = TBASE(ref, (ref).K, (ref).Kn, k0, 1) + rofs; \
                                S.sf0 = *(const f32x4*)r0_; S.sf1 = *(const f32x4*)(r0_ + 16); S.sf2 = *(const f32x4*)r1_; S.sf3 = *(const f32x4*)(r1_ + 16); } while (0)
 #define SLOAD_FV(ref, k0) do { const char* r0_ = TBASE(ref, (ref).V, (ref).Vn, k0, 0) + rofs; const char* r1_ = TBASE(ref, (ref).V, (ref).Vn, k0, 1) + rofs; \
-                               S.sf0 = *(const f32x4*)r0_; S.sf1 = *(const f32x4*)(r0_ + 16); S.sf2 = *(const f32x4*)r1_; S.sf3 = *(const f32x4*)(r1_ + 16); } while (0)
+                               S.sv0 = *(const f32x4*)r0_; S.sv1 = *(const f32x4*)(r0_ + 16); S.sv2 = *(const f32x4*)r1_; S.sv3 = *(const f32x4*)(r1_ + 16); } while (0)
 #define SWRITE_KF(bf) do { *(bf16x8*)(K_lds + (bf) * SHM_K + kws) = pack8(S.sf0, S.sf1); *(bf16x8*)(K_lds + (bf) * SHM_K + kws + 32 * 256) = pack8(S.sf2, S.sf3); } while (0)
-#define SWRITE_VF(bf) do { *(bf16x8*)(V_lds + (bf) * SHM_V + vst0) = pack8(S.sf0, S.sf1); *(bf16x8*)(V_lds + (bf) * SHM_V + vst0 + 8192) = pack8(S.sf2, S.sf3); } while (0)
+#define SWRITE_VF(bf) do { *(bf16x8*)(V_lds + (bf) * SHM_V + vst0) = pack8(S.sv0, S.sv1); *(bf16x8*)(V_lds + (bf) * SHM_V + vst0 + 8192) = pack8(S.sv2, S.sv3); } while (0)
 
 template <class TKV, bool SOLO>
 __device__ __forceinline__ void fox_prime(const BlockRef<TKV>& cur, char* lds, Seam& S) {
     constexpr bool F32 = same_t<TKV, float>::v;
-    const int tid = threadIdx.x, wid = __builtin_amdgcn_readfirstlane(tid >> 6), lane = tid & 63, r32 = lane & 31, hi = lane >> 5;
+    int tid = threadIdx.x; asm volatile("" : "+v"(tid));
+    const int wid = __builtin_amdgcn_readfirstlane(tid >> 6), lane = tid & 63, r32 = lane & 31, hi = lane >> 5;
     const int wq = SOLO ? 0 : wid;
     const int sr = tid >> 4, sc = (tid & 15) * 8, kws = KSWZ(sr, sc * 2); char* K_lds = lds + 2 * SHM_V;
     const unsigned rofs = (unsigned)(sr * KP + sc) * (unsigned)sizeof(TKV);
     constexpr int kb0 = 0;
 #pragma unroll
     for (int d0 = 0; d0 < 8; ++d0) S.qr[d0] = ld8h(cur.Q + (size_t)(wq * QBLK + r32) * QP + d0 * 16 + hi * 8);
-    if constexpr (F32) { SLOAD_FK(cur, kb0); VMW(); SWRITE_KF(0); SBAR(); SLOAD_FV(cur, kb0); }
+    if constexpr (F32) { SLOAD_FK(cur, kb0); SLOAD_FV(cur, kb0); SBAR(); SWRITE_KF(0); SBAR(); }
     else { SLOAD_H(cur, kb0); VMW(); SWRITE_HK(0); }
     __syncthreads();
 }
 template <class TKV, bool SOLO>
 __device__ __forceinline__ void fox_block(const BlockRef<TKV>& cur, const BlockRef<TKV>& nxt, char* lds, Seam& S) {
     constexpr bool F32 = same_t<TKV, float>::v;
-    constexpr bool SK = false;
-    const int tid = threadIdx.x, wid = __builtin_amdgcn_readfirstlane(tid >> 6), lane = tid & 63, r32 = lane & 31, hi = lane >> 5;
+    constexpr bool SK = SOLO;
+    int tid = threadIdx.x; asm volatile("" : "+v"(tid));
+    const int wid = __builtin_amdgcn_readfirstlane(tid >> 6), lane = tid & 63, r32 = lane & 31, hi = lane >> 5;
     const int wq = SOLO ? 0 : wid;
-    constexpr bool wact = true;
+    const bool wact = !SOLO || wid < 4;
     constexpr int j_lo = 0, kbn = 0;
     const int NT = cur.jhi;
     const int qlo = cur.P0 + wq * QBLK, qm = qlo + r32 - 4 * hi;
@@ -318,55 +320,58 @@
 #define MASKT(P0_, P1_, t) do { const int kb_ = KBASE(t); if (wact && kb_ + KVBLK - 1 > qlo) mask_tile(P0_, P1_, qm - kb_); } while (0)
 #define LOADCK(P0_, P1_, t) do { if (wact) loadck(P0_, P1_, cur.CK, KBASE(t) + 4 * hi); } while (0)
     constexpr int NQL = 8;
-#define SEAM_K0() do { VMWN(NQL); if constexpr (F32) { SWRITE_KF(0); SBAR(); SLOAD_FV(nxt, kbn); } else { SWRITE_HK(0); } SBAR(); } while (0)
+#define SEAM_K0() do { if constexpr (F32) { SWRITE_KF(0); } else { VMWN(NQL); SWRITE_HK(0); } SBAR(); } while (0)
     f32x16 pA0, pA1, pB0, pB1; float mnA, mnB, alA, alB; bf16x8 pa0, pa1, pa2, pa3;
     LOADCK(pA0, pA1, 0);
-    if constexpr (F32) { VMW(); SWRITE_VF(0); SBAR(); } else { SWRITE_HV(0); SBAR(); }
-    if (NT > 1) { if constexpr (F32) SLOAD_FK(cur, KBASE(1)); else SLOAD_H(cur, KBASE(1)); }
+    if constexpr (F32) { SWRITE_VF(0); SBAR(); } else { SWRITE_HV(0); SBAR(); }
+    if (NT > 1) { if constexpr (F32) { SLOAD_FK(cur, KBASE(1)); SLOAD_FV(cur, KBASE(1)); } else SLOAD_H(cur, KBASE(1)); }
     SBAR(); qkt<0, SK>(pA0, pA1, K_lds, r32, hi, S.qr, cqv, wact);
     if (NT > 1) { LOADCK(pB0, pB1, 1); SBAR(); }
-    if constexpr (F32) { if (NT > 1) { VMW(); SWRITE_KF(1); SBAR(); SLOAD_FV(cur, KBASE(1)); } }
-    MASKT(pA0, pA1, 0); partialSM(pA0, pA1, m_reg, mnA, alA);
-    if (NT > 1) { VMW(); if constexpr (F32) { SWRITE_VF(1); SBAR(); if (NT > 2) SLOAD_FK(cur, KBASE(2)); } else SWRITE_H(1); }
+    if constexpr (F32) { if (NT > 1) { SWRITE_KF(1); SBAR(); if (NT > 2) SLOAD_FK(cur, KBASE(2)); SBAR(); } }
+    if (wact) { MASKT(pA0, pA1, 0); partialSM(pA0, pA1, m_reg, mnA, alA); }
+    if (NT > 1) { if constexpr (F32) { SWRITE_VF(1); SBAR(); if (NT > 2) SLOAD_FV(cur, KBASE(2)); } else { VMW(); SWRITE_H(1); } }
     __syncthreads();
 #define HALF_STEP(PX0, PX1, mnX, alX, PY0, PY1, alY, t, KB, VB, SB) do {                                                      \
         SBAR(); qkt<KB, SK>(PX0, PX1, K_lds, r32, hi, S.qr, cqv, wact);                                                       \
-        finishSM(PY0, PY1, alY, l_reg, pa0, pa1, pa2, pa3); SBAR();                                                           \
-        if ((t) + 1 < NT) { if constexpr (F32) { VMW(); SWRITE_KF(SB); SBAR(); SLOAD_FV(cur, KBASE((t) + 1)); }               \
-                            else { SLOAD_H(cur, KBASE((t) + 1)); } SBAR(); LOADCK(PY0, PY1, (t) + 1); SBAR(); }               \
-        pv_tile<VB, ND>(o, vb0, pa0, pa1, pa2, pa3); MASKT(PX0, PX1, (t)); partialSM(PX0, PX1, m_reg, mnX, alX);        \
+        if (wact) finishSM(PY0, PY1, alY, l_reg, pa0, pa1, pa2, pa3); SBAR();                                                 \
+        if ((t) + 1 < NT) { if constexpr (F32) { SWRITE_KF(SB); SBAR(); LOADCK(PY0, PY1, (t) + 1); SBAR(); if ((t) + 2 < NT) SLOAD_FK(cur, KBASE((t) + 2)); SBAR(); } \
+                            else { SLOAD_H(cur, KBASE((t) + 1)); SBAR(); LOADCK(PY0, PY1, (t) + 1); SBAR(); } }               \
+        if (wact) { pv_tile<VB, ND>(o, vb0, pa0, pa1, pa2, pa3); MASKT(PX0, PX1, (t)); partialSM(PX0, PX1, m_reg, mnX, alX); } \
         __syncthreads();                                                                                                      \
-        if ((t) + 1 < NT) { VMW(); if constexpr (F32) { SWRITE_VF(SB); SBAR(); if ((t) + 2 < NT) SLOAD_FK(cur, KBASE((t) + 2)); } \
-                            else { SWRITE_H(SB); } }                                                                          \
-        RESC(alX); __syncthreads(); } while (0)
+        if ((t) + 1 < NT) { if constexpr (F32) { SWRITE_VF(SB); SBAR(); if ((t) + 2 < NT) SLOAD_FV(cur, KBASE((t) + 2)); } \
+                            else { VMW(); SWRITE_H(SB); } }                                                                   \
+        if (wact) RESC(alX); __syncthreads(); } while (0)
     for (int t = 1; t + 1 < NT; t += 2) {
         HALF_STEP(pB0, pB1, mnB, alB, pA0, pA1, alA, t, 1, 0, 0);
         HALF_STEP(pA0, pA1, mnA, alA, pB0, pB1, alB, t + 1, 0, 1, 1);
     }
     const bool even = (NT & 1) == 0;
     if (even) { SBAR(); qkt<1, SK>(pB0, pB1, K_lds, r32, hi, S.qr, cqv, wact); SBAR(); }
-    if constexpr (F32) { SLOAD_FK(nxt, kbn); SBAR(); } else { SLOAD_H(nxt, kbn); SBAR(); }
+    if constexpr (F32) { SLOAD_FK(nxt, kbn); SLOAD_FV(nxt, kbn); SBAR(); } else { SLOAD_H(nxt, kbn); SBAR(); }
     { const int wqn = SOLO ? 0 : wid;
 #pragma unroll
       for (int d0 = 0; d0 < 8; ++d0) S.qr[d0] = ld8h(nxt.Q + (size_t)(wqn * QBLK + r32) * QP + d0 * 16 + hi * 8); }
     SBAR();
-    finishSM(pA0, pA1, alA, l_reg, pa0, pa1, pa2, pa3); SBAR();
-    pv_tile<0, ND>(o, vb0, pa0, pa1, pa2, pa3);
-    if (even) { MASKT(pB0, pB1, NT - 1); partialSM(pB0, pB1, m_reg, mnB, alB); __syncthreads(); RESC(alB);
-        finishSM(pB0, pB1, alB, l_reg, pa0, pa1, pa2, pa3); SBAR(); pv_tile<1, ND>(o, vb0, pa0, pa1, pa2, pa3); }
+    if (wact) { finishSM(pA0, pA1, alA, l_reg, pa0, pa1, pa2, pa3); SBAR(); pv_tile<0, ND>(o, vb0, pa0, pa1, pa2, pa3); }
+    if (even) { if (wact) { MASKT(pB0, pB1, NT - 1); partialSM(pB0, pB1, m_reg, mnB, alB); } __syncthreads();
+        if (wact) { RESC(alB); finishSM(pB0, pB1, alB, l_reg, pa0, pa1, pa2, pa3); SBAR(); pv_tile<1, ND>(o, vb0, pa0, pa1, pa2, pa3); } }
     SBAR(); SEAM_K0();
     if (!SOLO || wid < 4) {
         const float inv = __builtin_amdgcn_rcpf(l_reg);
         const int cb = SOLO ? (wid & 3) * 32 : 0;
         bf16* Ow = cur.O + (size_t)(wq * QBLK + r32) * OP + 4 * hi + cb; const bf16* Gw = cur.G + (size_t)(wq * QBLK + r32) * GPI + 4 * hi + cb;
-#pragma unroll
-        for (int d0 = 0; d0 < ND; ++d0) {
-#pragma unroll
-            for (int g = 0; g < 4; ++g) { const uint2 gt = *(const uint2*)(Gw + d0 * 32 + 8 * g);
-                uint2 w; w.x = cvtpk(o[d0][4 * g] * inv * __uint_as_float(gt.x << 16), o[d0][4 * g + 1] * inv * __uint_as_float(gt.x & 0xffff0000u));
-                w.y = cvtpk(o[d0][4 * g + 2] * inv * __uint_as_float(gt.y << 16), o[d0][4 * g + 3] * inv * __uint_as_float(gt.y & 0xffff0000u));
+        uint2 gt[ND][4];
+#pragma unroll
+        for (int d0 = 0; d0 < ND; ++d0)
+#pragma unroll
+            for (int g = 0; g < 4; ++g) gt[d0][g] = *(const uint2*)(Gw + d0 * 32 + 8 * g);
+#pragma unroll
+        for (int d0 = 0; d0 < ND; ++d0)
+#pragma unroll
+            for (int g = 0; g < 4; ++g) { const uint2 t = gt[d0][g];
+                uint2 w; w.x = cvtpk(o[d0][4 * g] * inv * __uint_as_float(t.x << 16), o[d0][4 * g + 1] * inv * __uint_as_float(t.x & 0xffff0000u));
+                w.y = cvtpk(o[d0][4 * g + 2] * inv * __uint_as_float(t.y << 16), o[d0][4 * g + 3] * inv * __uint_as_float(t.y & 0xffff0000u));
                 *(uint2*)(Ow + d0 * 32 + 8 * g) = w; }
-            asm volatile("" ::: "memory"); }
     }
     __syncthreads();
 #undef RESC
@@ -411,7 +416,7 @@
 static_assert(WS_LOGF + (size_t)MT * 8 * 4 <= WS_CP && WS_CS + (size_t)DECB * NH * CSLD * 4 <= WS_ESS && WS_ESS + (size_t)MT * 32 * 4 <= WS_H2SS && WS_H2SS + (size_t)MT * 32 * 4 <= WS_RSTDE, "ws map a");
 static_assert(WS_XN + (size_t)MT * DM * 2 <= WS_PB && WS_PB + (size_t)MT * DPLE * 2 <= WS_Q && WS_Q + (size_t)MT * DATT * 2 <= WS_K && WS_UH + (size_t)(NG * UHROWS + 256) * UHLD * 2 <= WS_SBUF, "ws map b");
 static_assert(WS_SBUF + (size_t)NSSM_ITEMS * 256 * 128 * 4 <= WS_YACT && WS_YACT + (size_t)MT * DSSM * 2 <= WS_MIXED && WS_MIXED + (size_t)MT * DM * 2 <= WS_HB && WS_E + (size_t)MT * DM * 2 <= WS_QSS && WS_QSS + (size_t)MT * 32 * 4 <= WS_KSS && WS_KSS + (size_t)MT * 32 * 4 <= WS_END, "ws map c");
-constexpr int CW_TMO = 0, CW_BAR = 4096;
+constexpr int CW_TMO = 0, CW_BAR = 4096, CW_KCM = 8192;
 
 constexpr int NWAVES = 8, NTHR = 512;
 constexpr int RING_OFF = 0, RING_BYTES = 131072, LDSCTL_OFF = RING_BYTES, MISC_OFF = LDSCTL_OFF + 320, LDS_BYTES = 147456;
@@ -562,17 +567,20 @@
     __device__ __forceinline__ void operator()(EPI_ARGS) const {
         const int col0 = u.pn * BM + wc * 32 + 8 * fq, row0 = u.pm * BM + wr * 64 + fr;
 #pragma unroll
-        for (int ai = 0; ai < 2; ++ai)
+        for (int ai = 0; ai < 2; ++ai) { v4u ya[4][2], sg[4][2];
+#pragma unroll
+            for (int m = 0; m < 4; ++m)
+#pragma unroll
+                for (int bj = 0; bj < 2; ++bj) { const size_t o = (size_t)(row0 + ai * HALF + m * 16) * 1024 + col0 + bj * HALF; ya[m][bj] = *(const v4u*)(YACT + o); sg[m][bj] = *(const v4u*)(SGS + o); }
 #pragma unroll
             for (int m = 0; m < 4; ++m) { const int row = row0 + ai * HALF + m * 16;
 #pragma unroll
-                for (int bj = 0; bj < 2; ++bj) { const size_t o = (size_t)row * 1024 + col0 + bj * HALF;
-                    const v4u ya = *(const v4u*)(YACT + o), sg = *(const v4u*)(SGS + o); f32x4 v0 = acc[ai][bj][m][0], v1 = acc[ai][bj][m][1];
-                    v0[0] = bf_lo(ya.x) * sigmoidf_(v0[0]) * bf_lo(sg.x); v0[1] = bf_hi(ya.x) * sigmoidf_(v0[1]) * bf_hi(sg.x);
-                    v0[2] = bf_lo(ya.y) * sigmoidf_(v0[2]) * bf_lo(sg.y); v0[3] = bf_hi(ya.y) * sigmoidf_(v0[3]) * bf_hi(sg.y);
-                    v1[0] = bf_lo(ya.z) * sigmoidf_(v1[0]) * bf_lo(sg.z); v1[1] = bf_hi(ya.z) * sigmoidf_(v1[1]) * bf_hi(sg.z);
-                    v1[2] = bf_lo(ya.w) * sigmoidf_(v1[2]) * bf_lo(sg.w); v1[3] = bf_hi(ya.w) * sigmoidf_(v1[3]) * bf_hi(sg.w);
-                    *(v4u*)(MIXED + (size_t)row * DM + 1024 + col0 + bj * HALF) = pack8f(v0, v1); } }
+                for (int bj = 0; bj < 2; ++bj) { const v4u y = ya[m][bj], g = sg[m][bj]; f32x4 v0 = acc[ai][bj][m][0], v1 = acc[ai][bj][m][1];
+                    v0[0] = bf_lo(y.x) * sigmoidf_(v0[0]) * bf_lo(g.x); v0[1] = bf_hi(y.x) * sigmoidf_(v0[1]) * bf_hi(g.x);
+                    v0[2] = bf_lo(y.y) * sigmoidf_(v0[2]) * bf_lo(g.y); v0[3] = bf_hi(y.y) * sigmoidf_(v0[3]) * bf_hi(g.y);
+                    v1[0] = bf_lo(y.z) * sigmoidf_(v1[0]) * bf_lo(g.z); v1[1] = bf_hi(y.z) * sigmoidf_(v1[1]) * bf_hi(g.z);
+                    v1[2] = bf_lo(y.w) * sigmoidf_(v1[2]) * bf_lo(g.w); v1[3] = bf_hi(y.w) * sigmoidf_(v1[3]) * bf_hi(g.w);
+                    *(v4u*)(MIXED + (size_t)row * DM + 1024 + col0 + bj * HALF) = pack8f(v0, v1); } } }
     }
 };
 struct EpiOut { static constexpr bool PERM = true, AFTER_DRAIN = false;
@@ -581,13 +589,16 @@
         const int col0 = u.pn * BM + wc * 32 + 8 * fq, row0 = u.pm * BM + wr * 64 + fr;
         const float* xb = u.pm < MP / BM ? xp : xs - (size_t)MP * DM;
 #pragma unroll
-        for (int ai = 0; ai < 2; ++ai)
-#pragma unroll
-            for (int m = 0; m < 4; ++m) { const int row = row0 + ai * HALF + m * 16;
-#pragma unroll
-                for (int bj = 0; bj < 2; ++bj) { const size_t o = (size_t)row * DM + col0 + bj * HALF;
-                    const f32x4 v0 = acc[ai][bj][m][0] + *(const f32x4*)(xb + o), v1 = acc[ai][bj][m][1] + *(const f32x4*)(xb + o + 4);
-                    *(v4u*)(HB + o) = pack8f(v0, v1); } }
+        for (int ai = 0; ai < 2; ++ai) { f32x4 xr[4][2][2];
+#pragma unroll
+            for (int m = 0; m < 4; ++m)
+#pragma unroll
+                for (int bj = 0; bj < 2; ++bj) { const size_t o = (size_t)(row0 + ai * HALF + m * 16) * DM + col0 + bj * HALF; xr[m][bj][0] = *(const f32x4*)(xb + o); xr[m][bj][1] = *(const f32x4*)(xb + o + 4); }
+#pragma unroll
+            for (int m = 0; m < 4; ++m)
+#pragma unroll
+                for (int bj = 0; bj < 2; ++bj) { const size_t o = (size_t)(row0 + ai * HALF + m * 16) * DM + col0 + bj * HALF;
+                    *(v4u*)(HB + o) = pack8f(acc[ai][bj][m][0] + xr[m][bj][0], acc[ai][bj][m][1] + xr[m][bj][1]); } }
     }
 };
 struct EpiPg { static constexpr bool PERM = true, AFTER_DRAIN = false;
@@ -598,12 +609,16 @@
 #pragma unroll
         for (int bj = 0; bj < 2; ++bj) { gp[bj][0] = *(const f32x4*)(gpe + col0 + bj * HALF); gp[bj][1] = *(const f32x4*)(gpe + col0 + bj * HALF + 4); }
 #pragma unroll
-        for (int ai = 0; ai < 2; ++ai)
-#pragma unroll
-            for (int m = 0; m < 4; ++m) { const int row = row0 + ai * HALF + m * 16; const float rs = RSTDE[row]; float ss = 0.f;
+        for (int ai = 0; ai < 2; ++ai) { v4u ee[4][2], hv[4][2]; float rsv[4];
+#pragma unroll
+            for (int m = 0; m < 4; ++m) { rsv[m] = RSTDE[row0 + ai * HALF + m * 16];
+#pragma unroll
+                for (int bj = 0; bj < 2; ++bj) { const size_t o = (size_t)(row0 + ai * HALF + m * 16) * DM + col0 + bj * HALF; ee[m][bj] = *(const v4u*)(E + o); hv[m][bj] = *(const v4u*)(HB + o); } }
+#pragma unroll
+            for (int m = 0; m < 4; ++m) { const int row = row0 + ai * HALF + m * 16; const float rs = rsv[m]; float ss = 0.f;
 #pragma unroll
                 for (int bj = 0; bj < 2; ++bj) { const size_t o = (size_t)row * DM + col0 + bj * HALF;
-                    const v4u e = *(const v4u*)(E + o), hh = *(const v4u*)(HB + o); const f32x4 a0 = acc[ai][bj][m][0], a1 = acc[ai][bj][m][1];
+                    const v4u e = ee[m][bj], hh = hv[m][bj]; const f32x4 a0 = acc[ai][bj][m][0], a1 = acc[ai][bj][m][1];
                     f32x4 v0, v1;
                     v0[0] = bf_lo(hh.x) + bf_lo(e.x) * rs * gp[bj][0][0] * sigmoidf_(a0[0]); v0[1] = bf_hi(hh.x) + bf_hi(e.x) * rs * gp[bj][0][1] * sigmoidf_(a0[1]);
                     v0[2] = bf_lo(hh.y) + bf_lo(e.y) * rs * gp[bj][0][2] * sigmoidf_(a0[2]); v0[3] = bf_hi(hh.y) + bf_hi(e.y) * rs * gp[bj][0][3] * sigmoidf_(a0[3]);
@@ -612,7 +627,7 @@
                     ss += (v0[0] * v0[0] + v0[1] * v0[1]) + (v0[2] * v0[2] + v0[3] * v0[3]) + (v1[0] * v1[0] + v1[1] * v1[1]) + (v1[2] * v1[2] + v1[3] * v1[3]);
                     *(v4u*)(H2B + o) = pack8f(v0, v1); }
                 ss += __shfl_xor(ss, 16); ss += __shfl_xor(ss, 32);
-                if (fq == 0) H2SS[(size_t)row * 32 + u.pn * 4 + wc] = ss; }
+                if (fq == 0) H2SS[(size_t)row * 32 + u.pn * 4 + wc] = ss; } }
     }
 };
 struct EpiSsmS { static constexpr bool PERM = false, AFTER_DRAIN = false;
@@ -652,8 +667,11 @@
 };
 
 __device__ __forceinline__ void p0_transpose_item(const float* W, int ldw, int src_col0, bf16* WT, int K, int dst_row0, int k0, LAS float* scr, int lane) {
-#pragma unroll 8
-    for (int i = 0; i < 32; ++i) { const int kk = 2 * i + (lane >> 5); scr[kk * 33 + (lane & 31)] = W[(size_t)(k0 + kk) * ldw + src_col0 + (lane & 31)]; }
+    float tv[32];
+#pragma unroll
+    for (int i = 0; i < 32; ++i) tv[i] = W[(size_t)(k0 + 2 * i + (lane >> 5)) * ldw + src_col0 + (lane & 31)];
+#pragma unroll
+    for (int i = 0; i < 32; ++i) scr[(2 * i + (lane >> 5)) * 33 + (lane & 31)] = tv[i];
     LDS_WAIT(); asm volatile("" ::: "memory");
     const int c = lane & 7;
 #pragma unroll
@@ -662,15 +680,15 @@
         *(GAS v4u*)(WT + (size_t)(dst_row0 + n) * K + k0 + 8 * c) = o; }
     LDS_WAIT(); asm volatile("" ::: "memory");
 }
-__device__ __forceinline__ void ssm_tables(KArgs a, LAS unsigned char* lds, int g) {
+__device__ __forceinline__ void ssm_tables(KArgs a, LAS unsigned char* lds, int g, int q) {
     const int tid = threadIdx.x;
     LAS float* bbr = (LAS float*)lds;
     LAS float* bbi = bbr + 1024;
     LAS float* Cr = bbi + 1024;
     LAS float* Ci = Cr + 1024;
     LAS float* apr = Ci + 1024;
-    LAS float* api = apr + 33 * 64;
-    LAS float* Kc = api + 33 * 64;
+    LAS float* api = apr + 64 * 33;
+    LAS float* Kc = api + 64 * 33;
     if (tid < 64) { const int p = tid;
         const double dt = exp((double)a->in[I_LDT][g]);
         const double ar = a->in[I_ARE][g * 64 + p], ai = a->in[I_AIM][g * 64 + p];
@@ -679,37 +697,44 @@
         for (int c = 0; c < 16; ++c) { const double br = a->in[I_BRE][(size_t)(g * 64 + p) * 16 + c], bi = a->in[I_BIM][(size_t)(g * 64 + p) * 16 + c];
             bbr[p * 16 + c] = (float)(cr * br - ci * bi); bbi[p * 16 + c] = (float)(cr * bi + ci * br); }
         double pr = 1.0, pi = 0.0;
-        for (int t = 0; t <= 32; ++t) { apr[t * 64 + p] = (float)pr; api[t * 64 + p] = (float)pi; const double nr2 = pr * abr - pi * abi, ni2 = pr * abi + pi * abr; pr = nr2; pi = ni2; }
-        float* A32 = (float*)(a->ws + WS_A32); A32[(g * 64 + p) * 2] = apr[32 * 64 + p]; A32[(g * 64 + p) * 2 + 1] = api[32 * 64 + p];
-    }
-    for (int e = tid; e < 1024; e += NTHR) { Cr[e] = a->in[I_CRE][(size_t)g * 1024 + e]; Ci[e] = a->in[I_CIM][(size_t)g * 1024 + e]; }
+        for (int t = 0; t <= 32; ++t) { apr[p * 33 + t] = (float)pr; api[p * 33 + t] = (float)pi; const double nr2 = pr * abr - pi * abi, ni2 = pr * abi + pi * abr; pr = nr2; pi = ni2; }
+        if (q == 0) { float* A32 = (float*)(a->ws + WS_A32); A32[(g * 64 + p) * 2] = apr[p * 33 + 32]; A32[(g * 64 + p) * 2 + 1] = api[p * 33 + 32]; }
+    }
+    for (int e = tid; e < 1024; e += NTHR) { const int c = e >> 6, p = e & 63; Cr[p * 16 + c] = a->in[I_CRE][(size_t)g * 1024 + e]; Ci[p * 16 + c] = a->in[I_CIM][(size_t)g * 1024 + e]; }
     __syncthreads();
-    for (int e = tid; e < 8192; e += NTHR) { const int t = e >> 8, c = (e >> 4) & 15, c2 = e & 15; float sum = 0.f;
-        for (int p = 0; p < 64; ++p) { const float car = Cr[c * 64 + p] * apr[t * 64 + p] - Ci[c * 64 + p] * api[t * 64 + p], cai = Cr[c * 64 + p] * api[t * 64 + p] + Ci[c * 64 + p] * apr[t * 64 + p];
-            sum += car * bbr[p * 16 + c2] - cai * bbi[p * 16 + c2]; }
-        if (t == 0 && c == c2) sum += a->in[I_DSK][g * 16 + c];
-        Kc[e] = sum; }
+    { const int t = tid >> 4, c = tid & 15; float sum[16];
+#pragma unroll
+      for (int j = 0; j < 16; ++j) sum[j] = 0.f;
+      for (int p = 0; p < 64; ++p) { const float cr = Cr[p * 16 + c], ci = Ci[p * 16 + c], pr = apr[p * 33 + t], pi = api[p * 33 + t];
+          const float car = cr * pr - ci * pi, cai = cr * pi + ci * pr;
+#pragma unroll
+          for (int j4 = 0; j4 < 4; ++j4) { const f32x4 br = *(const LAS f32x4*)(bbr + p * 16 + 4 * j4), bi = *(const LAS f32x4*)(bbi + p * 16 + 4 * j4);
+#pragma unroll
+              for (int i = 0; i < 4; ++i) sum[4 * j4 + i] += car * br[i] - cai * bi[i]; } }
+      if (t == 0) sum[c] += a->in[I_DSK][g * 16 + c];
+#pragma unroll
+      for (int j4 = 0; j4 < 4; ++j4) *(LAS f32x4*)(Kc + (t * 16 + c) * 16 + 4 * j4) = (f32x4){sum[4 * j4], sum[4 * j4 + 1], sum[4 * j4 + 2], sum[4 * j4 + 3]}; }
     __syncthreads();
     bf16* MW = (bf16*)(a->ws + WS_MW_T) + (size_t)g * 512 * UHLD;
-    for (int idx = tid; idx < 512 * 80; idx += NTHR) { const int n = idx / 80, k0 = (idx % 80) * 8, s = n >> 4, c = n & 15; float v[8];
+    for (int idx = tid; idx < 128 * 80; idx += NTHR) { const int n = q * 128 + idx / 80, k0 = (idx % 80) * 8, s = n >> 4, c = n & 15; float v[8];
         if (k0 < 512) { const int s2 = k0 >> 4, c0 = k0 & 15;
 #pragma unroll
             for (int j = 0; j < 8; ++j) v[j] = s2 <= s ? Kc[((s - s2) * 16 + c) * 16 + c0 + j] : 0.f;
         } else if (k0 < 576) {
 #pragma unroll
-            for (int j = 0; j < 8; ++j) { const int p = k0 - 512 + j; v[j] = Cr[c * 64 + p] * apr[(s + 1) * 64 + p] - Ci[c * 64 + p] * api[(s + 1) * 64 + p]; }
+            for (int j = 0; j < 8; ++j) { const int p = k0 - 512 + j; v[j] = Cr[p * 16 + c] * apr[p * 33 + s + 1] - Ci[p * 16 + c] * api[p * 33 + s + 1]; }
         } else {
 #pragma unroll
-            for (int j = 0; j < 8; ++j) { const int p = k0 - 576 + j; v[j] = -(Cr[c * 64 + p] * api[(s + 1) * 64 + p] + Ci[c * 64 + p] * apr[(s + 1) * 64 + p]); }
+            for (int j = 0; j < 8; ++j) { const int p = k0 - 576 + j; v[j] = -(Cr[p * 16 + c] * api[p * 33 + s + 1] + Ci[p * 16 + c] * apr[p * 33 + s + 1]); }
         }
         v4u o; o.x = pk2(v[0], v[1]); o.y = pk2(v[2], v[3]); o.z = pk2(v[4], v[5]); o.w = pk2(v[6], v[7]);
         *(GAS v4u*)(MW + (size_t)n * UHLD + k0) = o; }
     bf16* BP = (bf16*)(a->ws + WS_BP_T) + (size_t)g * 256 * 512;
-    for (int idx = tid; idx < 256 * 64; idx += NTHR) { const int n = idx >> 6, k0 = (idx & 63) * 8, s2 = k0 >> 4, c0 = k0 & 15; float v[8];
+    for (int idx = tid; idx < 64 * 64; idx += NTHR) { const int n = q * 64 + (idx >> 6), k0 = (idx & 63) * 8, s2 = k0 >> 4, c0 = k0 & 15; float v[8];
 #pragma unroll
         for (int j = 0; j < 8; ++j) {
-            if (n < 64) v[j] = apr[(31 - s2) * 64 + n] * bbr[n * 16 + c0 + j] - api[(31 - s2) * 64 + n] * bbi[n * 16 + c0 + j];
-            else if (n < 128) { const int p = n - 64; v[j] = apr[(31 - s2) * 64 + p] * bbi[p * 16 + c0 + j] + api[(31 - s2) * 64 + p] * bbr[p * 16 + c0 + j]; }
+            if (n < 64) v[j] = apr[n * 33 + 31 - s2] * bbr[n * 16 + c0 + j] - api[n * 33 + 31 - s2] * bbi[n * 16 + c0 + j];
+            else if (n < 128) { const int p = n - 64; v[j] = apr[p * 33 + 31 - s2] * bbi[p * 16 + c0 + j] + api[p * 33 + 31 - s2] * bbr[p * 16 + c0 + j]; }
             else v[j] = 0.f; }
         v4u o; o.x = pk2(v[0], v[1]); o.y = pk2(v[2], v[3]); o.z = pk2(v[4], v[5]); o.w = pk2(v[6], v[7]);
         *(GAS v4u*)(BP + (size_t)n * 512 + k0) = o; }
@@ -719,10 +744,11 @@
 __device__ __forceinline__ void phase0(KArgs a, LAS unsigned char* lds) {
     const int tid = threadIdx.x, lane = tid & 63, wave = __builtin_amdgcn_readfirstlane(tid >> 6);
     const int gw = blockIdx.x * NWAVES + wave, NGW = gridDim.x * NWAVES;
-    if (blockIdx.x < NG) ssm_tables(a, lds, blockIdx.x);
+    for (int it = blockIdx.x; it < NG * 4; it += gridDim.x) ssm_tables(a, lds, it >> 2, it & 3);
     { LAS float* scr = (LAS float*)(lds + wave * 16384);
+      const int tw = gw, TNW = NGW;
       constexpr int I_IN = 32 * 192, I_GLU = 16 * 32, I_OUT = 32 * 64, I_PE = 4 * 64, I_PG = 32 * 64, NITEMS = I_IN + I_GLU + I_OUT + I_PE + I_PG;
-      for (int it = gw; it < NITEMS; it += NGW) { int r = it;
+      for (int it = tw; it < NITEMS; it += TNW) { int r = it;
           if (r < I_IN) { const int kb = r / 192, nb = r % 192; p0_transpose_item(a->in[I_WIN], DIN, 32 * nb + (nb >= 96 ? 8 : 0), (bf16*)(a->ws + WS_WIN_T), DM, 32 * nb, 64 * kb, scr, lane); continue; } r -= I_IN;
           if (r < I_GLU) { const int kb = r / 32, nb = r % 32; p0_transpose_item(a->in[I_WGLU], DSSM, 32 * nb, (bf16*)(a->ws + WS_WGLU_T), DSSM, 32 * nb, 64 * kb, scr, lane); continue; } r -= I_GLU;
           if (r < I_OUT) { const int kb = r / 64, nb = r % 64; p0_transpose_item(a->in[I_WOUT], DM, 32 * nb, (bf16*)(a->ws + WS_WOUT_T), DM, 32 * nb, 64 * kb, scr, lane); continue; } r -= I_OUT;
@@ -730,35 +756,58 @@
           { const int kb = r / 64, nb = r % 64; p0_transpose_item(a->in[I_WPG], DM, 32 * nb, (bf16*)(a->ws + WS_WPG_T), DM, 32 * nb, 64 * kb, scr, lane); } } }
     __syncthreads();
     LAS float* wfT = (LAS float*)lds;
-    for (int e = tid; e < DM * NH; e += NTHR) { const int k = e >> 3, h = e & 7; wfT[h * DM + k] = a->in[I_WIN][(size_t)k * DIN + OFF_F + h]; }
+    { float tw[32];
+#pragma unroll
+      for (int i = 0; i < 32; ++i) { const int e = tid + NTHR * i; tw[i] = a->in[I_WIN][(size_t)(e >> 3) * DIN + OFF_F + (e & 7)]; }
+#pragma unroll
+      for (int i = 0; i < 32; ++i) { const int e = tid + NTHR * i; wfT[(e & 7) * DM + (e >> 3)] = tw[i]; } }
     __syncthreads();
     f32x4 gi[8];
 #pragma unroll
     for (int j = 0; j < 8; ++j) gi[j] = *(const f32x4*)(a->in[I_GIN] + 256 * j + 4 * lane);
-    const float bfh = a->in[I_BF][lane & 7];
     float* LOGF = (float*)(a->ws + WS_LOGF);
+    const int hsel = (lane & 1) * 4 + ((lane >> 1) & 1) * 2 + ((lane >> 2) & 1);
+    const float bfs = a->in[I_BF][hsel];
+    f32x4 vn[8], vm[8]; f32x4 pn4, pm4;
+#define P0_LOAD(dst, pdst, r_) do { const bool pr_ = (r_) < MP; const float* xr_ = pr_ ? a->in[I_XP] + (size_t)(r_) * DM : a->in[I_XS] + (size_t)((r_) - MP) * DM; \
+        _Pragma("unroll") for (int j = 0; j < 8; ++j) dst[j] = *(const f32x4*)(xr_ + 256 * j + 4 * lane); \
+        pdst = *(const f32x4*)((pr_ ? a->in[I_PP] + (size_t)(r_) * DPLE : a->in[I_PS] + (size_t)((r_) - MP) * DPLE) + 4 * lane); } while (0)
+    if (gw < MT) P0_LOAD(vn, pn4, gw);
+    if (gw + NGW < MT) P0_LOAD(vm, pm4, gw + NGW);
     for (int row = gw; row < MT; row += NGW) {
         const bool pr = row < MP;
-        const float* xr = pr ? a->in[I_XP] + (size_t)row * DM : a->in[I_XS] + (size_t)(row - MP) * DM;
-        f32x4 v[8]; float ss = 0.f;
-#pragma unroll
-        for (int j = 0; j < 8; ++j) { v[j] = *(const f32x4*)(xr + 256 * j + 4 * lane); ss += (v[j][0] * v[j][0] + v[j][1] * v[j][1]) + (v[j][2] * v[j][2] + v[j][3] * v[j][3]); }
+        f32x4 v[8]; const f32x4 pv = pn4;
+#pragma unroll
+        for (int j = 0; j < 8; ++j) { v[j] = vn[j]; vn[j] = vm[j]; }
+        pn4 = pm4;
+        if (row + 2 * NGW < MT) P0_LOAD(vm, pm4, row + 2 * NGW);
+        float ss = 0.f;
+#pragma unroll
+        for (int j = 0; j < 8; ++j) { ss += (v[j][0] * v[j][0] + v[j][1] * v[j][1]) + (v[j][2] * v[j][2] + v[j][3] * v[j][3]); v[j] = v[j] * gi[j]; }
+        float d[8];
+#pragma unroll
+        for (int h = 0; h < 8; ++h) { float s = 0.f;
+#pragma unroll
+            for (int j = 0; j < 8; ++j) { const f32x4 w = *(const LAS f32x4*)(wfT + h * DM + 256 * j + 4 * lane); s += (v[j][0] * w[0] + v[j][1] * w[1]) + (v[j][2] * w[2] + v[j][3] * w[3]); }
+            d[h] = s; __builtin_amdgcn_sched_barrier(0); }
+        float a4[4], c2[2], fl;
+        { const bool b0 = lane & 1, b1 = lane & 2, b2 = lane & 4;
+#pragma unroll
+          for (int i = 0; i < 4; ++i) { const float snd = b0 ? d[i] : d[i + 4], kp = b0 ? d[i + 4] : d[i]; a4[i] = kp + __shfl_xor(snd, 1); }
+#pragma unroll
+          for (int i = 0; i < 2; ++i) { const float snd = b1 ? a4[i] : a4[i + 2], kp = b1 ? a4[i + 2] : a4[i]; c2[i] = kp + __shfl_xor(snd, 2); }
+          { const float snd = b2 ? c2[0] : c2[1], kp = b2 ? c2[1] : c2[0]; fl = kp + __shfl_xor(snd, 4); }
+          fl += __shfl_xor(fl, 8); fl += __shfl_xor(fl, 16); fl += __shfl_xor(fl, 32); }
         const float rstd = 1.0f / sqrtf(wave_sum(ss) * (1.0f / DM) + EPS);
         bf16* xo = (bf16*)(a->ws + WS_XN) + (size_t)row * DM;
 #pragma unroll
-        for (int j = 0; j < 8; ++j) { v[j] = v[j] * rstd * gi[j]; v2u w; w.x = pk2(v[j][0], v[j][1]); w.y = pk2(v[j][2], v[j][3]); *(GAS v2u*)(xo + 256 * j + 4 * lane) = w; }
-        float mine = 0.f;
-#pragma unroll 1
-        for (int h = 0; h < 8; ++h) { float s = 0.f;
-#pragma unroll
-            for (int j = 0; j < 8; ++j) { const f32x4 w = *(const LAS f32x4*)(wfT + h * DM + 256 * j + 4 * lane); s += (v[j][0] * w[0] + v[j][1] * w[1]) + (v[j][2] * w[2] + v[j][3] * w[3]); }
-            s = wave_sum(s); mine = (lane & 7) == h ? s : mine; }
-        if (lane < 8) { const float lf = log_sigmoid_(mine + bfh); LOGF[(size_t)row * 8 + lane] = lf;
-            (pr ? a->out + O_LFP + (size_t)row * 8 : a->out + O_LFS + (size_t)(row - MP) * 8)[lane] = lf; }
-        const float* prow = pr ? a->in[I_PP] + (size_t)row * DPLE : a->in[I_PS] + (size_t)(row - MP) * DPLE;
-        const f32x4 pv = *(const f32x4*)(prow + 4 * lane); v2u w; w.x = pk2(pv[0], pv[1]); w.y = pk2(pv[2], pv[3]);
+        for (int j = 0; j < 8; ++j) { const f32x4 n = v[j] * rstd; v2u w; w.x = pk2(n[0], n[1]); w.y = pk2(n[2], n[3]); *(GAS v2u*)(xo + 256 * j + 4 * lane) = w; }
+        if (lane < 8) { const float lf = log_sigmoid_(fl * rstd + bfs); LOGF[(size_t)row * 8 + hsel] = lf;
+            (pr ? a->out + O_LFP + (size_t)row * 8 : a->out + O_LFS + (size_t)(row - MP) * 8)[hsel] = lf; }
+        v2u w; w.x = pk2(pv[0], pv[1]); w.y = pk2(pv[2], pv[3]);
         *(GAS v2u*)((bf16*)(a->ws + WS_PB) + (size_t)row * DPLE + 4 * lane) = w;
     }
+#undef P0_LOAD
 }
 __device__ __forceinline__ void forget_cumsum(KArgs a, LAS unsigned char* lds) {
     const int bid = blockIdx.x, tid = threadIdx.x;
@@ -800,6 +849,34 @@
             a->out[O_SRS + (size_t)(j * NG + g) * NST + p] = a32r * hr - a32i * hi + sr; a->out[O_SIS + (size_t)(j * NG + g) * NST + p] = a32r * hi + a32i * hr + si; }
     }
 }
+__device__ __forceinline__ float dpp_rowsum16(float v) {
+    v += __int_as_float(__builtin_amdgcn_update_dpp(0, __float_as_int(v), 0xB1, 0xF, 0xF, true));
+    v += __int_as_float(__builtin_amdgcn_update_dpp(0, __float_as_int(v), 0x4E, 0xF, 0xF, true));
+    v += __int_as_float(__builtin_amdgcn_update_dpp(0, __float_as_int(v), 0x141, 0xF, 0xF, true));
+    v += __int_as_float(__builtin_amdgcn_update_dpp(0, __float_as_int(v), 0x140, 0xF, 0xF, true));
+    return v;
+}
+__device__ __forceinline__ void cache_knorm_pass(KArgs a, int widx, int nw, int lane) {
+    const float* CK = a->in[I_CK]; unsigned* kcm = (unsigned*)(a->ws + WS_CTL) + CW_KCM;
+    constexpr int IPB = PAST / 16;
+    for (int it = widx; it < DECB * IPB; it += nw) {
+        const int b = it / IPB, s0 = (it % IPB) * 16; float mx[4] = {0.f, 0.f, 0.f, 0.f};
+#pragma unroll 1
+        for (int g = 0; g < 4; ++g) { f32x4 v[4][4];
+#pragma unroll
+            for (int kk = 0; kk < 4; ++kk)
+#pragma unroll
+                for (int j = 0; j < 4; ++j) v[kk][j] = *(const f32x4*)(CK + (size_t)(b * PAST + s0 + 4 * g + kk) * 1024 + 4 * (lane + 64 * j));
+#pragma unroll
+            for (int kk = 0; kk < 4; ++kk)
+#pragma unroll
+                for (int j = 0; j < 4; ++j) { float ss = (v[kk][j][0] * v[kk][j][0] + v[kk][j][1] * v[kk][j][1]) + (v[kk][j][2] * v[kk][j][2] + v[kk][j][3] * v[kk][j][3]);
+                    ss = dpp_rowsum16(ss); ss += __shfl_xor(ss, 16); mx[j] = fmaxf(mx[j], ss); } }
+        if ((lane & 31) == 0) {
+#pragma unroll
+            for (int j = 0; j < 4; ++j) atomicMax(kcm + b * 8 + 2 * j + (lane >> 5), __float_as_uint(mx[j])); }
+    }
+}
 constexpr float PRUNE_T = 36.0f;
 __device__ __forceinline__ float dpp_max_step(float v, const int ctrl_sel) {
     int x = __float_as_int(v), y;
@@ -819,14 +896,18 @@
     for (int k = 1; k < NWAVES; ++k) m = fmaxf(m, red[k]);
     return __uint_as_float(__builtin_amdgcn_readfirstlane(__float_as_uint(m)));
 }
-__device__ __forceinline__ float fox_kmax2(KArgs a, int bh, LAS float* red, int tid) {
-    asm volatile("" : "+v"(tid));
+__device__ __forceinline__ float fox_kmax2(KArgs a, int bh, LAS float* red) {
+    int tid = threadIdx.x; asm volatile("" : "+v"(tid));
     const int b = bh >> 3, h = bh & 7; const float* KSS = (const float*)(a->ws + WS_KSS); float m = 0.f;
-    for (int t = tid; t < SEQ; t += NTHR) { const f32x4 v = *(const f32x4*)(KSS + ((size_t)(b * SEQ + t) * 8 + h) * 4); m = fmaxf(m, (v[0] + v[1]) + (v[2] + v[3])); }
+    f32x4 v[SEQ / NTHR];
+#pragma unroll
+    for (int i = 0; i < SEQ / NTHR; ++i) v[i] = *(const f32x4*)(KSS + ((size_t)(b * SEQ + tid + NTHR * i) * 8 + h) * 4);
+#pragma unroll
+    for (int i = 0; i < SEQ / NTHR; ++i) m = fmaxf(m, (v[i][0] + v[i][1]) + (v[i][2] + v[i][3]));
     return block_max(m, red, tid & 63, tid >> 6);
 }
-__device__ __forceinline__ int fox_jlo(KArgs a, int bh, int qb, float kmax2, LAS float* red, int tid) {
-    asm volatile("" : "+v"(tid));
+__device__ __forceinline__ int fox_jlo(KArgs a, int bh, int qb, float kmax2, LAS float* red) {
+    int tid = threadIdx.x; asm volatile("" : "+v"(tid));
     const int b = bh >> 3, h = bh & 7, P0 = qb * 256; const float* QSS = (const float*)(a->ws + WS_QSS); float q2 = 0.f;
     if (tid < 256) { const f32x4 v = *(const f32x4*)(QSS + ((size_t)(b * SEQ + P0 + tid) * 8 + h) * 4); q2 = (v[0] + v[1]) + (v[2] + v[3]); }
     const float qmax2 = block_max(q2, red, tid & 63, tid >> 6);
@@ -847,13 +928,28 @@
     r.CK = cp + jlo * 64; r.CQ = cp + qb * 256; r.np = 0x7fffffff; r.P0 = qb * 256 - jlo * 64; r.jhi = 4 * qb + 4 - jlo;
     return r;
 }
-__device__ __forceinline__ att::BlockRef<float> sample_ref(KArgs a, int bh) {
+__device__ __forceinline__ int sample_jlo(KArgs a, int bh, LAS float* red) {
+    int tid = threadIdx.x; asm volatile("" : "+v"(tid));
+    const int b = bh >> 3, h = bh & 7; float q2 = 0.f, k2 = 0.f;
+    if (tid < DECS) { const size_t o = ((size_t)(MP + b * DECS + tid) * 8 + h) * 4; const f32x4 vq = *(const f32x4*)((const float*)(a->ws + WS_QSS) + o), vk = *(const f32x4*)((const float*)(a->ws + WS_KSS) + o);
+        q2 = (vq[0] + vq[1]) + (vq[2] + vq[3]); k2 = (vk[0] + vk[1]) + (vk[2] + vk[3]); }
+    const float qmax2 = block_max(q2, red, tid & 63, tid >> 6);
+    const float kmax2 = fmaxf(block_max(k2, red, tid & 63, tid >> 6), __uint_as_float(((const unsigned*)(a->ws + WS_CTL))[CW_KCM + b * 8 + h]));
+    const float B = sqrtf(qmax2 * kmax2) * att::SCALE * 1.02f, thr = (PRUNE_T + 2.0f * B) * 11.313708498984761f;
+    const float* cs = (const float*)(a->ws + WS_CS) + (size_t)(b * NH + h) * CSLD;
+    const bool skip = tid < PAST / 64 && cs[64 * tid + 63] - cs[PAST] > thr;
+    const float cnt = (float)__popcll(__ballot(skip));
+    __syncthreads(); if ((tid & 63) == 0) red[8 + (tid >> 6)] = cnt; __syncthreads();
+    return __builtin_amdgcn_readfirstlane((int)red[8]);
+}
+__device__ __forceinline__ att::BlockRef<float> sample_ref(KArgs a, int bh, int jlo) {
     const int b = bh >> 3, h = bh & 7; att::BlockRef<float> r;
-    const size_t row0 = (size_t)MP + (size_t)b * DECS;
-    r.Q = (const bf16*)(a->ws + WS_Q) + row0 * 1024 + h * HD; r.K = a->in[I_CK] + (size_t)b * PAST * 1024 + h * HD; r.V = a->in[I_CV] + (size_t)b * PAST * 1024 + h * HD;
+    const size_t row0 = (size_t)MP + (size_t)b * DECS, key0 = (size_t)b * PAST + (size_t)jlo * 64;
+    r.Q = (const bf16*)(a->ws + WS_Q) + row0 * 1024 + h * HD; r.K = a->in[I_CK] + key0 * 1024 + h * HD; r.V = a->in[I_CV] + key0 * 1024 + h * HD;
     r.Kn = a->out + O_KS + (size_t)b * DECS * 1024 + h * HD; r.Vn = a->out + O_VS + (size_t)b * DECS * 1024 + h * HD;
     r.O = (bf16*)(a->ws + WS_MIXED) + row0 * DM + h * HD; r.G = (const bf16*)(a->ws + WS_SGA) + row0 * 1024 + h * HD;
-    r.CK = (const float*)(a->ws + WS_CS) + (size_t)(b * NH + h) * CSLD; r.CQ = r.CK + PAST; r.np = PAST; r.P0 = PAST; r.jhi = (PAST + 64) / 64;
+    const float* cs = (const float*)(a->ws + WS_CS) + (size_t)(b * NH + h) * CSLD;
+    r.CK = cs + jlo * 64; r.CQ = cs + PAST; r.np = PAST - jlo * 64; r.P0 = PAST - jlo * 64; r.jhi = (PAST + 64) / 64 - jlo;
     return r;
 }
 
@@ -886,6 +982,10 @@
           EpiInProj E{(bf16*)(ws + WS_Q), (bf16*)(ws + WS_K), (bf16*)(ws + WS_V), (bf16*)(ws + WS_SGA), (bf16*)(ws + WS_SGS), (bf16*)(ws + WS_UH),
                       A->out + O_KP, A->out + O_VP, A->out + O_KS, A->out + O_VS, (float*)(ws + WS_QSS), (float*)(ws + WS_KSS)};
           pg8::gemm_phase<EpiInProj, pg8::StaticOrder, true, true>(lds + RING_OFF, g, S, E); }
+        { const int nx = ((MT / 256) * (NIN / 256)) % G;
+          THREAD_IDS();
+          if (nx == 0 || G - nx < 8) cache_knorm_pass(A, bid * NWAVES + wave, G * NWAVES, lane);
+          else if (bid >= nx) cache_knorm_pass(A, (bid - nx) * NWAVES + wave, (G - nx) * NWAVES, lane); }
         { pg8::Gemm g{DPLE, DPLE, DPLE}; pg8::StaticOrder S; S.init((const bf16*)(ws + WS_PB), (const bf16*)(ws + WS_WPE_T), DPLE, DPLE, MT, DM, G, bid);
           EpiPle E{(bf16*)(ws + WS_E), (float*)(ws + WS_ESS)};
           pg8::gemm_phase<EpiPle, pg8::StaticOrder, true, true>(lds + RING_OFF, g, S, E); }
@@ -893,7 +993,17 @@
     }
 
     if (IN(2)) { KArgs A = launder_kernarg(); unsigned char* ws = A->ws; (void)ws; THREAD_IDS();
+        const bool sample_first = ((bid >> 3) & 1) != 0;
+#define SAMPLE_ATT() do { att::Seam S_; for (int L_ = bid; L_ < DECB * NH; L_ += G) { const att::BlockRef<float> cur_ = sample_ref(A, L_, sample_jlo(A, L_, (LAS float*)(lds + RING_OFF + 65536))); \
+            att::fox_prime<float, true>(cur_, (char*)lds_raw + RING_OFF, S_); att::fox_block<float, true>(cur_, cur_, (char*)lds_raw + RING_OFF, S_); VM_WAIT(); __syncthreads(); } } while (0)
+        if (sample_first) { SAMPLE_ATT(); }
+#if defined(PROBE_SUB) && PROBE_SUB == 3
+        if (sample_first) { SAMPLE_ATT(); }
+#endif
 #ifndef NO_SSM
+#if defined(PROBE_SUB) && PROBE_SUB == 1
+        for (int rep_ = 0; rep_ < 2; ++rep_)
+#endif
         { const int it0 = bid, it1 = bid + G, nit = it0 < NSSM_ITEMS ? (it1 < NSSM_ITEMS ? 2 : 1) : 0;
           if (nit > 0) {
             { pg8::Gemm g{UHLD, 512, 512}; SsmSched S{(const bf16*)(ws + WS_UH), (const bf16*)(ws + WS_BP_T), (size_t)256 * 512 * 2, 0, it0, it1, nit, 1};
@@ -909,16 +1019,19 @@
 #endif
         __syncthreads();
 #ifndef NO_PATT
+#if defined(PROBE_SUB) && PROBE_SUB == 2
+        for (int rep_ = 0; rep_ < 2; ++rep_)
+#endif
         { att::Seam S; int L = bid; LAS float* red = (LAS float*)(lds + RING_OFF + 65536);
           if (L < 512) {
-            int pass = 0; float km2 = fox_kmax2(A, L >> 4, red, tid);
-            att::BlockRef<att::bf16> cur = prompt_ref(A, L >> 4, L & 15, fox_jlo(A, L >> 4, L & 15, km2, red, tid));
+            int pass = 0; float km2 = fox_kmax2(A, L >> 4, red);
+            att::BlockRef<att::bf16> cur = prompt_ref(A, L >> 4, L & 15, fox_jlo(A, L >> 4, L & 15, km2, red));
             att::fox_prime<att::bf16, false>(cur, (char*)lds_raw + RING_OFF, S);
             for (;;) {
                 int Ln = L, passn = pass + 1; if (pass == 1) { passn = 0; Ln = L + G; }
                 const bool last = Ln >= 512;
                 const int qbn = passn == 0 ? (Ln & 15) : 31 - (Ln & 15); int jn = 0;
-                if (!last) { if (passn == 0) km2 = fox_kmax2(A, Ln >> 4, red, tid); jn = fox_jlo(A, Ln >> 4, qbn, km2, red, tid); }
+                if (!last) { if (passn == 0) km2 = fox_kmax2(A, Ln >> 4, red); jn = fox_jlo(A, Ln >> 4, qbn, km2, red); }
                 const att::BlockRef<att::bf16> nxt = last ? cur : prompt_ref(A, Ln >> 4, qbn, jn);
                 att::fox_block<att::bf16, false>(cur, nxt, (char*)lds_raw + RING_OFF, S);
                 if (last) break;
@@ -926,15 +1039,11 @@
             } } }
 #endif
         __syncthreads();
-#ifndef NO_SATT
-        { att::Seam S;
-          for (int L = bid; L < DECB * NH; L += G) {
-            const att::BlockRef<float> cur = sample_ref(A, L);
-            att::fox_prime<float, true>(cur, (char*)lds_raw + RING_OFF, S);
-            att::fox_block<float, true>(cur, cur, (char*)lds_raw + RING_OFF, S);
-            VM_WAIT(); __syncthreads();
-          } }
+        if (!sample_first) { SAMPLE_ATT(); }
+#if defined(PROBE_SUB) && PROBE_SUB == 3
+        if (!sample_first) { SAMPLE_ATT(); }
 #endif
+#undef SAMPLE_ATT
         if (BOTH(2)) GRID_BAR();
     }
 
```

Result: faster. 2.378 ms (-9.5%).
